# Performance work log

Hardware: AMD Instinct MI355X
Metric: run time of the kernel (lower is better)

Reference implementation:

```python
"""Hybrid diffusion / flow-matching backbone trunk: DEPTH post-norm (DeepNorm) layers over latent tokens with an un-noised context prefix.

Inputs:  x (BATCH, SEQ, D_MODEL) noisy latent tokens (flattened grid, row = t // GRID_W, col = t % GRID_W)
         c (BATCH, D_MODEL) conditioning vector, ctx (BATCH, CTX_LEN, D_MODEL) context tokens,
         c_ctx (D_MODEL,) learned modulation vector for context tokens, plus per-layer weights stacked on a leading DEPTH axis.
Output:  latent stream (BATCH, SEQ, D_MODEL).

Each layer: adaLN-modulated token-mixing sub-layer with three parallel branches (windowed GQA + sink,
differential attention, bidirectional gated DeltaNet) fed by one combined input projection, merged by
per-channel sigmoid gates, one output projection; then an adaLN-modulated gated ConvFFN. Both sub-layers
use x <- LayerNorm(alpha * x + gate * F(x)).
"""
import math
import jax
import jax.numpy as jnp
from jax import lax

D_MODEL = 2048
BATCH = 4
SEQ = 8192
DEPTH = 2

GRID_W = 64
CTX_LEN = 256
HEAD_DIM = 128
ROPE_THETA = 10000.0

WA_HEADS = 8
WA_KV_HEADS = 2
WINDOW = 128
WA_BLOCK = 128

DF_HEADS = 8
DF_QK_DIM = 64
DF_V_DIM = 2 * DF_QK_DIM
DF_Q_BLOCK = 128

DN_HEADS = 8
DN_DK = 128
DN_DV = 128
DN_CONV = 3
DN_CHUNK = 64

D_FF = 5632
FFN_CONV = 3

LN_EPS = 1e-6
RMS_EPS = 1e-6
DEEPNORM_ALPHA = (2 * DEPTH) ** 0.25
DEEPNORM_BETA = (8 * DEPTH) ** -0.25

WA_Q = WA_HEADS * HEAD_DIM
WA_KV = WA_KV_HEADS * HEAD_DIM
DF_QK = DF_HEADS * 2 * DF_QK_DIM
DF_V = DF_HEADS * DF_V_DIM
DN_QK = DN_HEADS * DN_DK
DN_V = DN_HEADS * DN_DV
DN_QKV = 2 * DN_QK + DN_V
IN_SPLITS = (WA_Q, WA_KV, WA_KV, DF_QK, DF_QK, DF_V, DN_QKV, DN_V, 2 * DN_HEADS, 2 * DN_HEADS, 3 * D_MODEL)
IN_WIDTH = sum(IN_SPLITS)

f32 = jnp.float32


def layer_norm(x, g=None, b=None):
    xf = x.astype(f32)
    mu = jnp.mean(xf, axis=-1, keepdims=True)
    var = jnp.mean(jnp.square(xf - mu), axis=-1, keepdims=True)
    y = (xf - mu) * lax.rsqrt(var + LN_EPS)
    if g is not None:
        y = y * g.astype(f32) + b.astype(f32)
    return y.astype(x.dtype)


def rms_norm(x, w):
    xf = x.astype(f32)
    return xf * lax.rsqrt(jnp.mean(jnp.square(xf), axis=-1, keepdims=True) + RMS_EPS) * w.astype(f32)


def l2_normalize(x):
    return x * lax.rsqrt(jnp.sum(jnp.square(x), axis=-1, keepdims=True) + 1e-6)


def ada_ln(x, shift, scale):
    return layer_norm(x) * (1 + scale[:, None]) + shift[:, None]


def dwconv_centred(x, w, b=None):
    k = w.shape[0]
    pad = k // 2
    n = x.shape[1]
    xp = jnp.pad(x, ((0, 0), (pad, pad), (0, 0)))
    y = xp[:, 0:n] * w[0]
    for i in range(1, k):
        y = y + xp[:, i:i + n] * w[i]
    return y if b is None else y + b


def axial_rope_tables(n, dim):
    rows = n // GRID_W
    row = jnp.repeat(jnp.arange(rows, dtype=f32), GRID_W)
    col = jnp.tile(jnp.arange(GRID_W, dtype=f32), rows)
    axis_dim = dim // 2
    inv_freq = ROPE_THETA ** (-jnp.arange(0, axis_dim, 2, dtype=f32) / axis_dim)
    ang_r = row[:, None] * inv_freq[None]
    ang_c = col[:, None] * inv_freq[None]
    ang = jnp.concatenate([ang_r, ang_r, ang_c, ang_c], axis=-1)
    return jnp.cos(ang), jnp.sin(ang)


def apply_axial_rope(x, cos, sin):
    x1, x2, x3, x4 = jnp.split(x.astype(f32), 4, axis=-1)
    rot = jnp.concatenate([-x2, x1, -x4, x3], axis=-1)
    return (x.astype(f32) * cos[:, None, :] + rot * sin[:, None, :]).astype(x.dtype)


def _in_split(p):
    offs, acc = [], 0
    for w in IN_SPLITS[:-1]:
        acc += w
        offs.append(acc)
    return jnp.split(p, offs, axis=-1)


def window_sink_attention(q, k, v, ck, cv, sink):
    bsz, n, h, d = q.shape
    g = h // WA_KV_HEADS
    nb = n // WA_BLOCK
    scale = d ** -0.5
    qb = q.reshape(bsz, nb, WA_BLOCK, WA_KV_HEADS, g, d)

    def band(t):
        tp = jnp.pad(t, ((0, 0), (WA_BLOCK, WA_BLOCK), (0, 0), (0, 0)))
        tp = tp.reshape(bsz, nb + 2, WA_BLOCK, WA_KV_HEADS, d)
        return jnp.concatenate([tp[:, :-2], tp[:, 1:-1], tp[:, 2:]], axis=2)

    kb, vb = band(k), band(v)
    s_loc = jnp.einsum('bnqkgd,bnjkd->bnkgqj', qb, kb).astype(f32) * scale
    qpos = jnp.arange(nb)[:, None] * WA_BLOCK + jnp.arange(WA_BLOCK)[None]
    kpos = jnp.arange(nb)[:, None] * WA_BLOCK - WA_BLOCK + jnp.arange(3 * WA_BLOCK)[None]
    kp = kpos[:, None, :]
    valid = (kp >= 0) & (kp < n) & (jnp.abs(kp - qpos[:, :, None]) <= WINDOW)
    s_loc = jnp.where(valid[None, :, None, None], s_loc, -jnp.inf)
    s_ctx = jnp.einsum('bnqkgd,bjkd->bnkgqj', qb, ck).astype(f32) * scale
    sink_b = sink.astype(f32).reshape(WA_KV_HEADS, g)[None, None, :, :, None, None]
    m = jnp.maximum(jnp.maximum(s_loc.max(-1, keepdims=True), s_ctx.max(-1, keepdims=True)), sink_b)
    p_loc = jnp.exp(s_loc - m)
    p_ctx = jnp.exp(s_ctx - m)
    inv_den = 1.0 / (p_loc.sum(-1, keepdims=True) + p_ctx.sum(-1, keepdims=True) + jnp.exp(sink_b - m))
    o = (jnp.einsum('bnkgqj,bnjkd->bnqkgd', p_loc * inv_den, vb.astype(f32))
         + jnp.einsum('bnkgqj,bjkd->bnqkgd', p_ctx * inv_den, cv.astype(f32)))
    return o.reshape(bsz, n, h * d)


def ctx_sink_attention(q, k, v, sink):
    bsz, L, h, d = q.shape
    g = h // WA_KV_HEADS
    qg = q.reshape(bsz, L, WA_KV_HEADS, g, d)
    s = jnp.einsum('bqkgd,bjkd->bkgqj', qg, k).astype(f32) * d ** -0.5
    sink_b = sink.astype(f32).reshape(WA_KV_HEADS, g)[None, :, :, None, None]
    m = jnp.maximum(s.max(-1, keepdims=True), sink_b)
    p = jnp.exp(s - m)
    p = p / (p.sum(-1, keepdims=True) + jnp.exp(sink_b - m))
    return jnp.einsum('bkgqj,bjkd->bqkgd', p, v.astype(f32)).reshape(bsz, L, h * d)


def diff_attend(q1, q2, k1, k2, v, lam):
    scale = q1.shape[-1] ** -0.5
    s1 = jnp.einsum('bqhd,bkhd->bhqk', q1, k1).astype(f32) * scale
    s2 = jnp.einsum('bqhd,bkhd->bhqk', q2, k2).astype(f32) * scale
    w = jax.nn.softmax(s1, axis=-1) - lam * jax.nn.softmax(s2, axis=-1)
    return jnp.einsum('bhqk,bkhd->bqhd', w, v.astype(f32))


def diff_attention_blocks(q1, q2, k1, k2, v, lam):
    bsz, n, h, dq = q1.shape
    nb = n // DF_Q_BLOCK

    def blocks(t):
        return jnp.moveaxis(t.reshape(bsz, nb, DF_Q_BLOCK, h, dq), 1, 0)

    o = lax.map(lambda qq: diff_attend(qq[0], qq[1], k1, k2, v, lam), (blocks(q1), blocks(q2)))
    return jnp.moveaxis(o, 0, 1).reshape(bsz, n, h, v.shape[-1])


def diff_post(o, subln, lam_init):
    bsz, n = o.shape[:2]
    return (rms_norm(o, subln) * (1.0 - lam_init)).reshape(bsz, n, DF_V)


def gdn_prep(qkv, conv_w):
    qkv = jax.nn.silu(dwconv_centred(qkv, conv_w)).astype(f32)
    q, k, v = jnp.split(qkv, [DN_QK, 2 * DN_QK], axis=-1)
    bsz, n = q.shape[:2]
    q = l2_normalize(q.reshape(bsz, n, DN_HEADS, DN_DK)) * DN_DK ** -0.5
    k = l2_normalize(k.reshape(bsz, n, DN_HEADS, DN_DK))
    v = v.reshape(bsz, n, DN_HEADS, DN_DV)
    return q, k, v


def gdn_gates(a, b, a_log, dt_bias):
    bsz, n = a.shape[:2]
    a = a.astype(f32).reshape(bsz, n, 2, DN_HEADS)
    b = b.astype(f32).reshape(bsz, n, 2, DN_HEADS)
    g = -jnp.exp(a_log.astype(f32)) * jax.nn.softplus(a + dt_bias.astype(f32))
    return g, jax.nn.sigmoid(b)


def gated_delta_chunked(q, k, v, g, beta, s0, want_out):
    bsz, n, h, dk = k.shape
    dv = v.shape[-1]
    c = DN_CHUNK
    nc = n // c

    def chunks(t):
        return jnp.moveaxis(t.reshape((bsz, nc, c) + t.shape[2:]), 2, 3)

    qc, kc, vc, gc, bc = chunks(q), chunks(k), chunks(v), chunks(g), chunks(beta)
    gcum = jnp.cumsum(gc, axis=-1)
    tril = jnp.tril(jnp.ones((c, c), bool))
    tril_strict = jnp.tril(jnp.ones((c, c), bool), -1)
    decay = jnp.where(tril, jnp.exp(jnp.minimum(gcum[..., :, None] - gcum[..., None, :], 0.0)), 0.0)
    kb = kc * bc[..., None]
    m_low = jnp.where(tril_strict, jnp.einsum('bnhid,bnhjd->bnhij', kb, kc) * decay, 0.0)
    a_mat = m_low + jnp.eye(c, dtype=f32)
    rhs = jnp.concatenate([vc * bc[..., None], kb * jnp.exp(gcum)[..., None]], axis=-1)
    sol = lax.linalg.triangular_solve(a_mat, rhs, left_side=True, lower=True, unit_diagonal=True)
    u, w = sol[..., :dv], sol[..., dv:]
    kdec = kc * jnp.exp(gcum[..., -1:] - gcum)[..., None]
    glast = jnp.exp(gcum[..., -1])
    xs = (u, w, kdec, glast)
    if want_out:
        attn = jnp.einsum('bnhid,bnhjd->bnhij', qc, kc) * decay
        qg = qc * jnp.exp(gcum)[..., None]
        xs = xs + (attn, qg)
    xs = tuple(jnp.moveaxis(t, 1, 0) for t in xs)

    def step(s, inp):
        u_i, w_i, kdec_i, gl_i = inp[:4]
        v_new = u_i - jnp.einsum('bhcd,bhde->bhce', w_i, s)
        s_new = s * gl_i[..., None, None] + jnp.einsum('bhcd,bhce->bhde', kdec_i, v_new)
        o_i = None
        if want_out:
            attn_i, qg_i = inp[4:]
            o_i = jnp.einsum('bhcd,bhde->bhce', qg_i, s) + jnp.einsum('bhij,bhje->bhie', attn_i, v_new)
        return s_new, o_i

    s_final, o = lax.scan(step, s0, xs)
    if not want_out:
        return None, s_final
    o = jnp.moveaxis(jnp.moveaxis(o, 0, 1), 2, 3).reshape(bsz, n, h, dv)
    return o, s_final


def gdn_bidirectional(q, k, v, g, beta, s0, want_out):
    o_f, s_f = gated_delta_chunked(q, k, v, g[:, :, 0], beta[:, :, 0], s0[0], want_out)
    flip = lambda t: jnp.flip(t, axis=1)
    o_b, s_b = gated_delta_chunked(flip(q), flip(k), flip(v), flip(g[:, :, 1]), flip(beta[:, :, 1]), s0[1], want_out)
    o = o_f + flip(o_b) if want_out else None
    return o, (s_f, s_b)


def gdn_output(o, z, w):
    bsz, n = z.shape[:2]
    zf = z.astype(f32).reshape(bsz, n, DN_HEADS, DN_DV)
    return (rms_norm(o, w) * jax.nn.silu(zf)).reshape(bsz, n, DN_V)


def merge_branches(ya, yb, yc, gates, w_pa, w_pb, w_pc, w_o):
    dt = w_o.dtype
    ga, gb, gc = jnp.split(jax.nn.sigmoid(gates.astype(f32)), 3, axis=-1)
    m = ga * (ya.astype(dt) @ w_pa) + gb * (yb.astype(dt) @ w_pb) + gc * (yc.astype(dt) @ w_pc)
    return m.astype(dt) @ w_o


def mix_sublayer(hx, hc, rope_a, rope_d, layer, w_in, sink, lam_q1, lam_k1, lam_q2, lam_k2, df_subln,
                 dn_conv, dn_a_log, dn_dt_bias, dn_norm, w_pa, w_pb, w_pc, w_o, ctx_out):
    bsz, n, _ = hx.shape
    L = hc.shape[1]
    (qa, ka, va, qd, kd, vd, qkv_n, z_n, a_n, b_n, gates) = _in_split(hx @ w_in)
    (qa_c, ka_c, va_c, qd_c, kd_c, vd_c, qkv_nc, z_nc, a_nc, b_nc, gates_c) = _in_split(hc @ w_in)
    cos_a, sin_a = rope_a
    cos_d, sin_d = rope_d

    qa = apply_axial_rope(qa.reshape(bsz, n, WA_HEADS, HEAD_DIM), cos_a, sin_a)
    ka = apply_axial_rope(ka.reshape(bsz, n, WA_KV_HEADS, HEAD_DIM), cos_a, sin_a)
    va = va.reshape(bsz, n, WA_KV_HEADS, HEAD_DIM)
    ka_c = ka_c.reshape(bsz, L, WA_KV_HEADS, HEAD_DIM)
    va_c = va_c.reshape(bsz, L, WA_KV_HEADS, HEAD_DIM)
    ya = window_sink_attention(qa, ka, va, ka_c, va_c, sink)

    lam_init = 0.8 - 0.6 * math.exp(-0.3 * layer)
    lam = (jnp.exp(jnp.sum(lam_q1.astype(f32) * lam_k1.astype(f32)))
           - jnp.exp(jnp.sum(lam_q2.astype(f32) * lam_k2.astype(f32))) + lam_init)
    qd = qd.reshape(bsz, n, DF_HEADS, 2, DF_QK_DIM)
    kd = kd.reshape(bsz, n, DF_HEADS, 2, DF_QK_DIM)
    qd_c = qd_c.reshape(bsz, L, DF_HEADS, 2, DF_QK_DIM)
    kd_c = kd_c.reshape(bsz, L, DF_HEADS, 2, DF_QK_DIM)
    vd_c = vd_c.reshape(bsz, L, DF_HEADS, DF_V_DIM)
    q1 = apply_axial_rope(qd[:, :, :, 0], cos_d, sin_d)
    q2 = apply_axial_rope(qd[:, :, :, 1], cos_d, sin_d)
    k1 = jnp.concatenate([kd_c[:, :, :, 0], apply_axial_rope(kd[:, :, :, 0], cos_d, sin_d)], axis=1)
    k2 = jnp.concatenate([kd_c[:, :, :, 1], apply_axial_rope(kd[:, :, :, 1], cos_d, sin_d)], axis=1)
    v_all = jnp.concatenate([vd_c, vd.reshape(bsz, n, DF_HEADS, DF_V_DIM)], axis=1)
    yb = diff_post(diff_attention_blocks(q1, q2, k1, k2, v_all, lam), df_subln, lam_init)

    zero = jnp.zeros((bsz, DN_HEADS, DN_DK, DN_DV), f32)
    qn_c, kn_c, vn_c = gdn_prep(qkv_nc, dn_conv)
    g_c, beta_c = gdn_gates(a_nc, b_nc, dn_a_log, dn_dt_bias)
    on_c, s_ctx = gdn_bidirectional(qn_c, kn_c, vn_c, g_c, beta_c, (zero, zero), ctx_out)
    qn, kn, vn = gdn_prep(qkv_n, dn_conv)
    g_n, beta_n = gdn_gates(a_n, b_n, dn_a_log, dn_dt_bias)
    on, _ = gdn_bidirectional(qn, kn, vn, g_n, beta_n, s_ctx, True)
    yc = gdn_output(on, z_n, dn_norm)

    out_x = merge_branches(ya, yb, yc, gates, w_pa, w_pb, w_pc, w_o)
    if not ctx_out:
        return out_x, None
    ya_c = ctx_sink_attention(qa_c.reshape(bsz, L, WA_HEADS, HEAD_DIM), ka_c, va_c, sink)
    yb_c = diff_post(diff_attend(qd_c[:, :, :, 0], qd_c[:, :, :, 1], kd_c[:, :, :, 0], kd_c[:, :, :, 1], vd_c, lam),
                     df_subln, lam_init)
    yc_c = gdn_output(on_c, z_nc, dn_norm)
    out_c = merge_branches(ya_c, yb_c, yc_c, gates_c, w_pa, w_pb, w_pc, w_o)
    return out_x, out_c


def conv_ffn(h, w_up, conv_w, conv_b, w_down):
    u = dwconv_centred(h @ w_up, conv_w, conv_b)
    a, b = jnp.split(u, 2, axis=-1)
    return (jax.nn.silu(a) * b) @ w_down


def setup_inputs(seed: int = 0) -> dict:
    key = jax.random.key(seed)
    ks = jax.random.split(key, 32)
    cnt = [0]

    def nxt():
        cnt[0] += 1
        return ks[cnt[0] - 1]

    def nrm(shape, std):
        return jax.random.normal(nxt(), shape, f32) * std

    D = D_MODEL
    beta = DEEPNORM_BETA
    dt = jnp.exp(jax.random.uniform(nxt(), (DEPTH, 2, DN_HEADS), f32, math.log(1e-3), math.log(1e-1)))
    a_log = jnp.log(jax.random.uniform(nxt(), (DEPTH, 2, DN_HEADS), f32, 1.0, 16.0))
    return {
        'x': nrm((BATCH, SEQ, D), 1.0),
        'c': nrm((BATCH, D), 1.0),
        'ctx': nrm((BATCH, CTX_LEN, D), 1.0),
        'c_ctx': nrm((D,), 1.0),
        'w_mod': nrm((DEPTH, D, 6 * D), D ** -0.5),
        'b_mod': nrm((DEPTH, 6 * D), 0.01),
        'w_in': nrm((DEPTH, D, IN_WIDTH), D ** -0.5),
        'wa_sink': nrm((DEPTH, WA_HEADS), 1.0),
        'df_lam_q1': nrm((DEPTH, DF_QK_DIM), 0.1),
        'df_lam_k1': nrm((DEPTH, DF_QK_DIM), 0.1),
        'df_lam_q2': nrm((DEPTH, DF_QK_DIM), 0.1),
        'df_lam_k2': nrm((DEPTH, DF_QK_DIM), 0.1),
        'df_subln': 1.0 + nrm((DEPTH, DF_V_DIM), 0.02),
        'dn_conv': nrm((DEPTH, DN_CONV, DN_QKV), DN_CONV ** -0.5),
        'dn_a_log': a_log,
        'dn_dt_bias': dt + jnp.log(-jnp.expm1(-dt)),
        'dn_norm': 1.0 + nrm((DEPTH, DN_DV), 0.02),
        'w_branch_a': nrm((DEPTH, WA_Q, D), WA_Q ** -0.5 * beta),
        'w_branch_b': nrm((DEPTH, DF_V, D), DF_V ** -0.5 * beta),
        'w_branch_c': nrm((DEPTH, DN_V, D), DN_V ** -0.5 * beta),
        'w_o': nrm((DEPTH, D, D), D ** -0.5 * beta),
        'ln1_g': 1.0 + nrm((DEPTH, D), 0.02),
        'ln1_b': nrm((DEPTH, D), 0.01),
        'w_up': nrm((DEPTH, D, 2 * D_FF), D ** -0.5),
        'ffn_conv_w': nrm((DEPTH, FFN_CONV, 2 * D_FF), FFN_CONV ** -0.5),
        'ffn_conv_b': nrm((DEPTH, 2 * D_FF), 0.01),
        'w_down': nrm((DEPTH, D_FF, D), D_FF ** -0.5 * beta),
        'ln2_g': 1.0 + nrm((DEPTH, D), 0.02),
        'ln2_b': nrm((DEPTH, D), 0.01),
    }


def reference(x, c, ctx, c_ctx, w_mod, b_mod, w_in, wa_sink, df_lam_q1, df_lam_k1, df_lam_q2, df_lam_k2,
              df_subln, dn_conv, dn_a_log, dn_dt_bias, dn_norm, w_branch_a, w_branch_b, w_branch_c, w_o,
              ln1_g, ln1_b, w_up, ffn_conv_w, ffn_conv_b, w_down, ln2_g, ln2_b):
    n = x.shape[1]
    rope_a = axial_rope_tables(n, HEAD_DIM)
    rope_d = axial_rope_tables(n, DF_QK_DIM)
    cc = c_ctx[None]
    cx = ctx
    for l in range(DEPTH):
        ctx_out = l < DEPTH - 1
        mx = jnp.split(jax.nn.silu(c) @ w_mod[l] + b_mod[l], 6, axis=-1)
        mc = jnp.split(jax.nn.silu(cc) @ w_mod[l] + b_mod[l], 6, axis=-1)
        hx = ada_ln(x, mx[0], mx[1])
        hc = ada_ln(cx, mc[0], mc[1])
        ox, oc = mix_sublayer(hx, hc, rope_a, rope_d, l, w_in[l], wa_sink[l], df_lam_q1[l], df_lam_k1[l],
                              df_lam_q2[l], df_lam_k2[l], df_subln[l], dn_conv[l], dn_a_log[l], dn_dt_bias[l],
                              dn_norm[l], w_branch_a[l], w_branch_b[l], w_branch_c[l], w_o[l], ctx_out)
        x = layer_norm(DEEPNORM_ALPHA * x + mx[2][:, None] * ox, ln1_g[l], ln1_b[l])
        fx = conv_ffn(ada_ln(x, mx[3], mx[4]), w_up[l], ffn_conv_w[l], ffn_conv_b[l], w_down[l])
        x = layer_norm(DEEPNORM_ALPHA * x + mx[5][:, None] * fx, ln2_g[l], ln2_b[l])
        if ctx_out:
            cx = layer_norm(DEEPNORM_ALPHA * cx + mc[2][:, None] * oc, ln1_g[l], ln1_b[l])
            fc = conv_ffn(ada_ln(cx, mc[3], mc[4]), w_up[l], ffn_conv_w[l], ffn_conv_b[l], w_down[l])
            cx = layer_norm(DEEPNORM_ALPHA * cx + mc[5][:, None] * fc, ln2_g[l], ln2_b[l])
    return x
```

## Files before the change

kernel.hip:

```cpp
#include <hip/hip_runtime.h>
#include <cstdio>
#include <cstdint>
#include <cmath>
namespace pg8 {
#define PG8_LAS __attribute__((address_space(3)))
typedef unsigned short bf16_t;
typedef short bf16x8 __attribute__((ext_vector_type(8)));
typedef float f32x4 __attribute__((ext_vector_type(4)));
typedef unsigned u32x4 __attribute__((ext_vector_type(4)));
constexpr int BM = 256, BK = 64, HALF = 128, HTB = HALF * BK * 2  , STAGE_BYTES = 8 * HTB, NXCD = 8, WGM = 8;

__host__ __device__ __forceinline__ int lds_byte(int r, int c) { const int st = (r >> 4) * 2 + (c >> 5), rr = r & 15, cc = c & 31, ob = rr * 64 + cc * 2; return st * 1024 + (ob ^ (((ob >> 9) & 1) << 5)); }
__host__ __device__ __forceinline__ void stage_rc(int b, int& R, int& C) { const int st = b / 1024, sb = b % 1024, swz = sb ^ (((sb >> 9) & 1) << 5); R = (st >> 1) * 16 + swz / 64; C = (st & 1) * 32 + (swz % 64) / 2; }
__host__ __device__ __forceinline__ int perm32(int rho) { const int n = rho >> 4, i = rho & 15; return 8 * (i >> 2) + 4 * n + (i & 3); }

struct Unit { int pm, pn; };
struct Gemm { const bf16_t* A; const bf16_t* Bt; int M, N, K, lda; };

struct StaticOrder {
    int nM, nN, nwg, G, c;
    __host__ __device__ void init(int M, int N, int G_, int c_) { nM = M / BM; nN = N / BM; nwg = nM * nN; G = G_; c = c_; }
    __host__ __device__ bool next(int i, Unit& u) const {
        const long L = (long)i * G + c; if (L >= nwg) return false;
        int wgid = (int)L; { const int q = nwg / NXCD, r = nwg % NXCD, xcd = wgid % NXCD, off = wgid / NXCD; wgid = (xcd < r ? xcd * (q + 1) : r * (q + 1) + (xcd - r) * q) + off; }
        const int nig = WGM * nN, gid = wgid / nig, fm = gid * WGM, gsz = (nM - fm) < WGM ? (nM - fm) : WGM;
        u.pm = fm + ((wgid % nig) % gsz); u.pn = (wgid % nig) / gsz; return true;
    }
    __device__ __forceinline__ void a_ready(const Unit&) const {}
    __device__ __forceinline__ void done(const Unit&) const {}
};
struct LatentOrder : StaticOrder {
    __host__ __device__ void init(int N, int G_, int c_) { StaticOrder::init(64 * BM, N, G_, c_); }
    __host__ __device__ bool next(int i, Unit& u) const { if (!StaticOrder::next(i, u)) return false; u.pm += 1 + (u.pm >= 32 ? 1 : 0); return true; }
};


__device__ __forceinline__ unsigned cvt_pk_bf16(float lo, float hi) { unsigned r; asm volatile("v_cvt_pk_bf16_f32 %0, %1, %2" : "=v"(r) : "v"(lo), "v"(hi)); return r; }
__device__ __forceinline__ float bf_lo(unsigned w) { return __uint_as_float(w << 16); }
__device__ __forceinline__ float bf_hi(unsigned w) { return __uint_as_float(w & 0xffff0000u); }
__device__ __forceinline__ float sigm(float x) { return 1.0f / (1.0f + __expf(-x)); }

struct EpiF32 {
    static constexpr bool PERM = false, AFTER_DRAIN = false;
    float* C; int ldc;
    __device__ __forceinline__ void operator()(const f32x4 (&acc)[2][2][4][2], const Unit& u, int wr, int wc, int fr, int fq) const {
        const int row0 = u.pm * BM + wr * 64 + fr, col0 = u.pn * BM + wc * 32 + 4 * fq;
#pragma unroll
        for (int ai = 0; ai < 2; ++ai)
#pragma unroll
            for (int m = 0; m < 4; ++m) { float* rowp = C + (size_t)(row0 + ai * HALF + m * 16) * ldc + col0;
#pragma unroll
                for (int bj = 0; bj < 2; ++bj)
#pragma unroll
                    for (int n = 0; n < 2; ++n) *(f32x4*)(rowp + bj * HALF + n * 16) = acc[ai][bj][m][n]; }
    }
};
struct EpiBf16 {
    static constexpr bool PERM = true, AFTER_DRAIN = false;
    bf16_t* O; int ldc;
    __device__ __forceinline__ void operator()(const f32x4 (&acc)[2][2][4][2], const Unit& u, int wr, int wc, int fr, int fq) const {
        const int row0 = u.pm * BM + wr * 64 + fr, col0 = u.pn * BM + wc * 32 + 8 * fq;
#pragma unroll
        for (int ai = 0; ai < 2; ++ai)
#pragma unroll
            for (int m = 0; m < 4; ++m) { bf16_t* rowp = O + (size_t)(row0 + ai * HALF + m * 16) * ldc + col0;
#pragma unroll
                for (int bj = 0; bj < 2; ++bj) { const f32x4 v0 = acc[ai][bj][m][0], v1 = acc[ai][bj][m][1];
                    u32x4 w; w.x = cvt_pk_bf16(v0[0], v0[1]); w.y = cvt_pk_bf16(v0[2], v0[3]); w.z = cvt_pk_bf16(v1[0], v1[1]); w.w = cvt_pk_bf16(v1[2], v1[3]);
                    *(u32x4*)(rowp + bj * HALF) = w; } }
    }
};
template <int MODE> struct EpiMerge {
    static constexpr bool PERM = true, AFTER_DRAIN = false;
    const bf16_t* G; int ldg; float* TOT; bf16_t* Mo; int ldc;
    __device__ __forceinline__ void operator()(const f32x4 (&acc)[2][2][4][2], const Unit& u, int wr, int wc, int fr, int fq) const {
        asm volatile("" : "+v"(fr), "+v"(fq));
        const int row0 = u.pm * BM + wr * 64 + fr, col0 = u.pn * BM + wc * 32 + 8 * fq;
#pragma unroll
        for (int ai = 0; ai < 2; ++ai)
#pragma unroll
            for (int m = 0; m < 4; ++m) { const size_t row = (size_t)(row0 + ai * HALF + m * 16);
#pragma unroll
                for (int bj = 0; bj < 2; ++bj) { const int col = col0 + bj * HALF;
                    const u32x4 gw = *(const u32x4*)(G + row * ldg + col);
                    f32x4 g0 = (f32x4){bf_lo(gw.x), bf_hi(gw.x), bf_lo(gw.y), bf_hi(gw.y)}, g1 = (f32x4){bf_lo(gw.z), bf_hi(gw.z), bf_lo(gw.w), bf_hi(gw.w)};
                    f32x4 v0 = acc[ai][bj][m][0] * g0, v1 = acc[ai][bj][m][1] * g1;
                    float* tp = TOT + row * ldc + col;
                    if (MODE >= 1) { v0 += *(const f32x4*)tp; v1 += *(const f32x4*)(tp + 4); }
                    if (MODE <= 1) { *(f32x4*)tp = v0; *(f32x4*)(tp + 4) = v1; }
                    else { u32x4 w; w.x = cvt_pk_bf16(v0[0], v0[1]); w.y = cvt_pk_bf16(v0[2], v0[3]); w.z = cvt_pk_bf16(v1[0], v1[1]); w.w = cvt_pk_bf16(v1[2], v1[3]);
                        *(u32x4*)(Mo + row * ldc + col) = w; } }
                asm volatile("" ::: "memory"); }
    }
};
struct EpiInProj {
    static constexpr bool PERM = true, AFTER_DRAIN = false;
    bf16_t* P; int ldp; float* AB; const float* ropeA; const float* ropeD; const float* a_log; const float* dt_bias; float sA, sD;
    __device__ __forceinline__ void operator()(const f32x4 (&acc)[2][2][4][2], const Unit& u, int wr, int wc, int fr, int fq) const {
        asm volatile("" : "+v"(fr), "+v"(fq));
        const int pn = u.pn, tib = u.pm % 33; const bool is_ctx = (tib == 0);
        const int row0 = u.pm * BM + wr * 64 + fr, t0 = tib * 256 - 256 + wr * 64 + fr, cl = wc * 32 + 8 * fq;
        int type; float scale = 1.f;
        if (pn <= 3) { type = 1; scale = sA; } else if (pn == 4) type = 1; else if (pn == 5) type = 0; else if (pn <= 9) { type = 2; scale = sD; } else if (pn <= 13) type = 2;
        else if (pn <= 33) type = 0; else if (pn <= 57) type = 3; else type = 4;
        if (type == 4) {
            if (wc == 0) {
                const int c = 8 * fq;
#pragma unroll
                for (int ai = 0; ai < 2; ++ai)
#pragma unroll
                    for (int m = 0; m < 4; ++m) { const size_t row = (size_t)(row0 + ai * HALF + m * 16); f32x4 v0 = acc[ai][0][m][0], v1 = acc[ai][0][m][1]; float o[8] = {v0[0], v0[1], v0[2], v0[3], v1[0], v1[1], v1[2], v1[3]};
#pragma unroll
                        for (int k = 0; k < 8; ++k) { if (c < 16) { const float x = o[k] + dt_bias[c + k]; const float sp = fmaxf(x, 0.f) + log1pf(__expf(-fabsf(x))); o[k] = -__expf(a_log[c + k]) * sp; } else o[k] = sigm(o[k]); }
                        *(f32x4*)(AB + row * 32 + c) = (f32x4){o[0], o[1], o[2], o[3]}; *(f32x4*)(AB + row * 32 + c + 4) = (f32x4){o[4], o[5], o[6], o[7]}; }
            }
            return;
        }
#pragma unroll
        for (int ai = 0; ai < 2; ++ai)
#pragma unroll
            for (int m = 0; m < 4; ++m) { const size_t row = (size_t)(row0 + ai * HALF + m * 16); const int t = t0 + ai * HALF + m * 16;
#pragma unroll
                for (int bj = 0; bj < 2; ++bj) { const int c = cl + bj * HALF; f32x4 v0 = acc[ai][bj][m][0], v1 = acc[ai][bj][m][1];
                    if ((type == 1 || type == 2) && !is_ctx) {
                        const float* tab;
                        if (type == 1) { const int p0 = (c & 127) >> 1; const int pos = (p0 >= 32) ? (t & 63) : (t >> 6); tab = ropeA + (pos * 32 + (p0 & 31)) * 2; }
                        else { const int p0 = (c & 63) >> 1; const int pos = (p0 >= 16) ? (t & 63) : (t >> 6); tab = ropeD + (pos * 16 + (p0 & 15)) * 2; }
                        const f32x4 cs0 = *(const f32x4*)tab, cs1 = *(const f32x4*)(tab + 4);
                        f32x4 r0, r1;
                        r0[0] = v0[0] * cs0[0] - v0[1] * cs0[1]; r0[1] = v0[1] * cs0[0] + v0[0] * cs0[1]; r0[2] = v0[2] * cs0[2] - v0[3] * cs0[3]; r0[3] = v0[3] * cs0[2] + v0[2] * cs0[3];
                        r1[0] = v1[0] * cs1[0] - v1[1] * cs1[1]; r1[1] = v1[1] * cs1[0] + v1[0] * cs1[1]; r1[2] = v1[2] * cs1[2] - v1[3] * cs1[3]; r1[3] = v1[3] * cs1[2] + v1[2] * cs1[3];
                        v0 = r0; v1 = r1;
                    }
                    if (type == 3) {
#pragma unroll
                        for (int k = 0; k < 4; ++k) { v0[k] = sigm(v0[k]); v1[k] = sigm(v1[k]); } }
                    v0 = v0 * scale; v1 = v1 * scale;
                    u32x4 w; w.x = cvt_pk_bf16(v0[0], v0[1]); w.y = cvt_pk_bf16(v0[2], v0[3]); w.z = cvt_pk_bf16(v1[0], v1[1]); w.w = cvt_pk_bf16(v1[2], v1[3]);
                    *(u32x4*)(P + row * ldp + pn * BM + c) = w; }
                asm volatile("" ::: "memory"); }
    }
};

template <class Epi, class Sched, bool ALIGN_EPI = false, bool SP2 = false>
__device__ __forceinline__ void gemm_phase(PG8_LAS unsigned char* lds, const Gemm g, const Sched& S, const Epi& E) {
    int tid_ = threadIdx.x; asm volatile("" : "+v"(tid_));
    const int tid = tid_, wid = __builtin_amdgcn_readfirstlane(tid >> 6), lane = tid & 63, wr = wid >> 2, wc = wid & 3, fr = lane & 15, fq = lane >> 4;
    const int K = g.K, nt = K / BK;
    unsigned voffA[2], voffB[2];
#pragma unroll
    for (int i = 0; i < 2; ++i) { int R, C; stage_rc(tid * 16 + i * 8192, R, C); const int Rb = Epi::PERM ? ((R & ~31) + perm32(R & 31)) : R;
        voffA[i] = (unsigned)(R * g.lda + C) * 2u; voffB[i] = (unsigned)(Rb * K + C) * 2u; }
    const size_t kstep = (size_t)(BK * 2);
    const size_t hstepB = (size_t)HALF * K * 2, hstepA = (size_t)HALF * g.lda * 2;
    const size_t tstepA = 2 * hstepA, tstepB = 2 * hstepB;
    const unsigned ldsw = (unsigned)wid * 1024u;
    const int aoff = lds_byte(wr * 64 + fr, fq * 8), boff = lds_byte(wc * 32 + fr, fq * 8);
#define PG8_SA(b, h) (((b) * 2 + (h)) * HTB)
#define PG8_SB(b, h) ((4 + (b) * 2 + (h)) * HTB)
#define PG8_STAGE(bufoff, gbase, voff) do { _Pragma("unroll") for (int _i = 0; _i < 2; ++_i) \
        __builtin_amdgcn_global_load_lds((const unsigned*)((const char*)(gbase) + (voff)[_i]), (PG8_LAS unsigned*)(lds + (bufoff) + ldsw + _i * 8192), 16, 0, 0); } while (0)
#define PG8_LDA(dst, b, h) do { _Pragma("unroll") for (int m = 0; m < 4; ++m) _Pragma("unroll") for (int k = 0; k < 2; ++k) dst[m][k] = *(const PG8_LAS bf16x8*)(lds + PG8_SA(b, h) + aoff + m * 2048 + k * 1024); } while (0)
#define PG8_LDB(dst, b, h) do { _Pragma("unroll") for (int n = 0; n < 2; ++n) _Pragma("unroll") for (int k = 0; k < 2; ++k) dst[n][k] = *(const PG8_LAS bf16x8*)(lds + PG8_SB(b, h) + boff + n * 2048 + k * 1024); } while (0)
#define PG8_MMA(ai, bj, At, Bt) do { __builtin_amdgcn_s_setprio(1); _Pragma("unroll") for (int m = 0; m < 4; ++m) _Pragma("unroll") for (int n = 0; n < 2; ++n) _Pragma("unroll") for (int k = 0; k < 2; ++k) \
        acc[ai][bj][m][n] = __builtin_amdgcn_mfma_f32_16x16x32_bf16(Bt[n][k], At[m][k], acc[ai][bj][m][n], 0, 0, 0); __builtin_amdgcn_s_setprio(0); } while (0)
#define PG8_WAIT_V(n) asm volatile("s_waitcnt vmcnt(" #n ")" ::: "memory")
#define PG8_WAIT_L(n) asm volatile("s_waitcnt lgkmcnt(" #n ")" ::: "memory")
#define PG8_BAR __builtin_amdgcn_s_barrier()
#define PG8_SCHED __builtin_amdgcn_sched_barrier(0)
    Unit cur, nxt; int ui = 0;
    if (!S.next(0, cur)) return;
    f32x4 acc[2][2][4][2];
#pragma unroll
    for (int a = 0; a < 2; ++a)
#pragma unroll
        for (int b = 0; b < 2; ++b)
#pragma unroll
            for (int m = 0; m < 4; ++m)
#pragma unroll
                for (int n = 0; n < 2; ++n) acc[a][b][m][n] = (f32x4){0.f, 0.f, 0.f, 0.f};
    bf16x8 At[4][2], B0[2][2], B1[2][2];
    const char* cA = (const char*)g.A + (size_t)cur.pm * tstepA; const char* cB = (const char*)g.Bt + (size_t)cur.pn * tstepB;
    S.a_ready(cur);
    if constexpr (SP2) {
        PG8_STAGE(PG8_SB(0, 0), cB, voffB); PG8_STAGE(PG8_SB(0, 1), cB + hstepB, voffB); PG8_STAGE(PG8_SA(0, 0), cA, voffA); PG8_STAGE(PG8_SA(0, 1), cA + hstepA, voffA);
        if (wr == 1) PG8_BAR;
        PG8_WAIT_V(2); PG8_BAR;
        PG8_STAGE(PG8_SB(1, 0), cB + kstep, voffB); PG8_STAGE(PG8_SA(1, 0), cA + kstep, voffA); PG8_STAGE(PG8_SB(1, 1), cB + hstepB + kstep, voffB);
        PG8_WAIT_V(6); PG8_BAR;
    } else {
        PG8_STAGE(PG8_SB(0, 0), cB, voffB); PG8_STAGE(PG8_SA(0, 0), cA, voffA); PG8_STAGE(PG8_SB(0, 1), cB + hstepB, voffB); PG8_STAGE(PG8_SA(0, 1), cA + hstepA, voffA);
        if (wr == 1) PG8_BAR;
        PG8_WAIT_V(4); PG8_BAR;
        PG8_STAGE(PG8_SB(1, 0), cB + kstep, voffB); PG8_STAGE(PG8_SA(1, 0), cA + kstep, voffA); PG8_STAGE(PG8_SB(1, 1), cB + hstepB + kstep, voffB);
        PG8_WAIT_V(6); PG8_BAR;
    }
    for (;;) {
        const bool has_next = S.next(ui + 1, nxt);
        const char* nA = has_next ? (const char*)g.A + (size_t)nxt.pm * tstepA : cA; const char* nB = has_next ? (const char*)g.Bt + (size_t)nxt.pn * tstepB : cB;
        for (int t = 0; t < nt; t += 2) {
            const bool last = (t == nt - 2);
            const char* a1 = cA + (size_t)(t + 1) * kstep;
            const char* a2 = last ? nA : cA + (size_t)(t + 2) * kstep; const char* b2 = last ? nB : cB + (size_t)(t + 2) * kstep;
            const char* a3 = a2 + kstep; const char* b3 = b2 + kstep;
            if (last && has_next) S.a_ready(nxt);
            if constexpr (SP2) {
            PG8_LDB(B0, 0, 0); PG8_LDB(B1, 0, 1); PG8_SCHED; PG8_LDA(At, 0, 0); PG8_STAGE(PG8_SA(1, 1), a1 + hstepA, voffA);
            PG8_WAIT_V(8); PG8_WAIT_L(0); PG8_BAR; PG8_MMA(0, 0, At, B0); PG8_MMA(0, 1, At, B1); PG8_BAR; PG8_SCHED;
            PG8_LDA(At, 0, 1); PG8_STAGE(PG8_SB(0, 0), b2, voffB); PG8_STAGE(PG8_SB(0, 1), b2 + hstepB, voffB); PG8_STAGE(PG8_SA(0, 0), a2, voffA);
            PG8_WAIT_V(8); PG8_WAIT_L(0); PG8_BAR; PG8_MMA(1, 0, At, B0); PG8_MMA(1, 1, At, B1); PG8_BAR; PG8_SCHED;
            PG8_LDB(B0, 1, 0); PG8_LDB(B1, 1, 1); PG8_SCHED; PG8_LDA(At, 1, 0); PG8_STAGE(PG8_SA(0, 1), a2 + hstepA, voffA);
            PG8_WAIT_V(8); PG8_WAIT_L(0); PG8_BAR; PG8_MMA(0, 0, At, B0); PG8_MMA(0, 1, At, B1); PG8_BAR; PG8_SCHED;
            PG8_LDA(At, 1, 1); PG8_STAGE(PG8_SB(1, 0), b3, voffB); PG8_STAGE(PG8_SB(1, 1), b3 + hstepB, voffB); PG8_STAGE(PG8_SA(1, 0), a3, voffA);
            PG8_WAIT_V(8); PG8_WAIT_L(0); PG8_BAR; PG8_MMA(1, 0, At, B0); PG8_MMA(1, 1, At, B1); PG8_BAR; PG8_SCHED;
            } else {
            PG8_LDB(B0, 0, 0); PG8_SCHED; PG8_LDA(At, 0, 0); PG8_STAGE(PG8_SA(1, 1), a1 + hstepA, voffA);
            PG8_WAIT_L(8); PG8_BAR; PG8_WAIT_L(0); PG8_MMA(0, 0, At, B0); PG8_BAR; PG8_SCHED;
            PG8_LDB(B1, 0, 1); PG8_STAGE(PG8_SB(0, 0), b2, voffB);
            PG8_BAR; PG8_WAIT_L(0); PG8_MMA(0, 1, At, B1); PG8_BAR;
            PG8_LDA(At, 0, 1); PG8_STAGE(PG8_SA(0, 0), a2, voffA);
            PG8_BAR; PG8_WAIT_L(0); PG8_MMA(1, 0, At, B0); PG8_BAR; PG8_SCHED;
            PG8_STAGE(PG8_SB(0, 1), b2 + hstepB, voffB);
            PG8_WAIT_V(6); PG8_BAR; PG8_MMA(1, 1, At, B1); PG8_BAR;
            PG8_LDB(B0, 1, 0); PG8_SCHED; PG8_LDA(At, 1, 0); PG8_STAGE(PG8_SA(0, 1), a2 + hstepA, voffA);
            PG8_WAIT_L(8); PG8_BAR; PG8_WAIT_L(0); PG8_MMA(0, 0, At, B0); PG8_BAR; PG8_SCHED;
            PG8_LDB(B1, 1, 1); PG8_STAGE(PG8_SB(1, 0), b3, voffB);
            PG8_BAR; PG8_WAIT_L(0); PG8_MMA(0, 1, At, B1); PG8_BAR;
            PG8_LDA(At, 1, 1); PG8_STAGE(PG8_SA(1, 0), a3, voffA);
            PG8_BAR; PG8_WAIT_L(0); PG8_MMA(1, 0, At, B0); PG8_BAR; PG8_SCHED;
            PG8_STAGE(PG8_SB(1, 1), b3 + hstepB, voffB);
            PG8_WAIT_V(6); PG8_BAR; PG8_MMA(1, 1, At, B1); PG8_BAR;
            }
        }
        if constexpr (ALIGN_EPI) { if (wr == 0) PG8_BAR; }
        if constexpr (!Epi::AFTER_DRAIN) { E(acc, cur, wr, wc, fr, fq); S.done(cur); }
        if (!has_next) break;
#pragma unroll
        for (int a = 0; a < 2; ++a)
#pragma unroll
            for (int b = 0; b < 2; ++b)
#pragma unroll
                for (int m = 0; m < 4; ++m)
#pragma unroll
                    for (int n = 0; n < 2; ++n) acc[a][b][m][n] = (f32x4){0.f, 0.f, 0.f, 0.f};
        cur = nxt; cA = nA; cB = nB; ++ui;
        if constexpr (ALIGN_EPI) { if (wr == 1) PG8_BAR; }
    }
    PG8_WAIT_V(0);
    if constexpr (!ALIGN_EPI) { if (wr == 0) PG8_BAR; }
    PG8_BAR;
    if constexpr (Epi::AFTER_DRAIN) { E.fused(acc, cur, wr, wc, fr, fq, lds, wid, lane); S.done(cur); }
#undef PG8_SA
#undef PG8_SB
#undef PG8_STAGE
#undef PG8_LDA
#undef PG8_LDB
#undef PG8_MMA
#undef PG8_WAIT_V
#undef PG8_WAIT_L
#undef PG8_BAR
#undef PG8_SCHED
}
}

constexpr int DM = 2048, NBATCH = 4, SEQ = 8192, CTXL = 256, RB = CTXL + SEQ  , HB = 2  , HR = HB * RB  ;
constexpr int DFF = 5632, NUP = 2 * DFF, NMOD = 6 * DM, NCH = RB / 64  ;
constexpr int LDP = 14848;
constexpr int NWIN = 15104, INW = 14880;
constexpr int C_QA = 0, C_KA = 1024, C_VA = 1280, C_QD = 1536, C_KD = 2560, C_VD = 3584, C_QKV = 4608, C_Z = 7680, C_G = 8704;
constexpr float LN_EPS = 1e-6f, DN_ALPHA = 1.41421356237f  , LOG2E = 1.4426950408889634f;
constexpr int NWAVES = 8, NTHR = 512;
constexpr size_t MiB = 1u << 20;
constexpr size_t WS_CTL = 0, CTL_ZERO_BYTES = 1 * MiB;
constexpr size_t WS_MOD = 1 * MiB;
constexpr size_t WS_ROPEA = WS_MOD + 512 * 1024, WS_ROPED = WS_ROPEA + 32768, WS_LAM = WS_ROPED + 16384;
constexpr size_t WS_CX = 2 * MiB;
constexpr size_t WS_WIN = 10 * MiB, WS_WPA = 69 * MiB, WS_WPB = 73 * MiB, WS_WPC = 77 * MiB, WS_WO = 81 * MiB, WS_WUP = 89 * MiB, WS_WDN = 133 * MiB;
constexpr size_t WS_H = 155 * MiB;
constexpr size_t WS_AB = 221 * MiB;
constexpr size_t WS_GL = WS_AB + 5 * MiB / 2;
constexpr size_t WS_P = 224 * MiB;
constexpr size_t WS_G = 703 * MiB;
constexpr size_t GU_BYTES = 73728, GU_W = 0, GU_QG = 16384, GU_KD = 32768, GU_AT = 49152, GU_U = 57344;
constexpr size_t WS_END = WS_G + 297 * MiB;
constexpr size_t WS_TOT = WS_G, WS_M = WS_G + 132 * MiB, WS_OX = WS_P, WS_U = WS_P, WS_ACT = WS_G, WS_FX = WS_P;
static_assert((size_t)HR * LDP * 2 <= 479 * MiB && (size_t)4224 * GU_BYTES <= 297 * MiB && (size_t)HR * NUP * 2 <= 479 * MiB && (size_t)HR * DFF * 2 <= 297 * MiB, "d_ws map");
constexpr size_t WS_TRASH = 512 * 1024;
constexpr int CW_BAR = 4096, CW_Q = 16384;
constexpr int RING_BYTES = 131072, LDSCTL_OFF = RING_BYTES, LDS_BYTES = 147456;

#define GAS __attribute__((address_space(1)))
#define LAS __attribute__((address_space(3)))
typedef unsigned short bf16_t;
typedef short bf16x8 __attribute__((ext_vector_type(8)));
typedef short s16x4 __attribute__((ext_vector_type(4)));
typedef float f32x4 __attribute__((ext_vector_type(4)));
typedef float f32x2 __attribute__((ext_vector_type(2)));
typedef float f32x16 __attribute__((ext_vector_type(16)));
typedef unsigned u32x4 __attribute__((ext_vector_type(4)));
typedef unsigned u32x2 __attribute__((ext_vector_type(2)));
using pg8::cvt_pk_bf16; using pg8::bf_lo; using pg8::bf_hi; using pg8::sigm;
__device__ __forceinline__ float wave_sum(float v) {
#pragma unroll
    for (int o = 1; o < 64; o <<= 1) v += __shfl_xor(v, o);
    return v;
}
__device__ __forceinline__ int tid_opaque() { int t = threadIdx.x; asm volatile("" : "+v"(t)); return t; }
__device__ __forceinline__ float silu_f(float x) { return x / (1.0f + __expf(-x)); }
__device__ __forceinline__ int crow(int r, int hi) { return (r & 3) + 8 * (r >> 2) + 4 * hi; }
__device__ __forceinline__ bf16x8 pack8(float a0, float a1, float a2, float a3, float a4, float a5, float a6, float a7) {
    u32x4 w; w.x = cvt_pk_bf16(a0, a1); w.y = cvt_pk_bf16(a2, a3); w.z = cvt_pk_bf16(a4, a5); w.w = cvt_pk_bf16(a6, a7); return __builtin_bit_cast(bf16x8, w); }
typedef short v4i16_t __attribute__((ext_vector_type(4)));
__device__ __forceinline__ s16x4 lds_tr(LAS const unsigned char* p) { return __builtin_bit_cast(s16x4, __builtin_amdgcn_ds_read_tr16_b64_v4i16((LAS v4i16_t*)p)); }
#define MFMA32(a, b, c) __builtin_amdgcn_mfma_f32_32x32x16_bf16((a), (b), (c), 0, 0, 0)

#define XB_TMO      128
#define XB_XCNT(j)  (256  + 64 * (j))
#define XB_XSUB(j)  (1280 + 64 * (j))
#define XB_XGEN(j)  (2304 + 64 * (j))
#define XB_TOP      3328
#define XB_TOPGEN   3392
#define XCD_BAR_WORDS 3456
#define XB_SPIN_CAP (1u << 18)

__device__ __forceinline__ unsigned xb_ld(unsigned* p)              { return __hip_atomic_load(p, __ATOMIC_RELAXED, __HIP_MEMORY_SCOPE_AGENT); }
__device__ __forceinline__ unsigned xb_add(unsigned* p, unsigned v) { return __hip_atomic_fetch_add(p, v, __ATOMIC_RELAXED, __HIP_MEMORY_SCOPE_AGENT); }
__device__ __forceinline__ unsigned xb_xcc_id() { return (unsigned)__builtin_amdgcn_s_getreg((3 << 11) | 20) & 0xFu; }
#define XB_SPIN(cond, bar) do { unsigned _sp = 0; while (cond) { __builtin_amdgcn_s_sleep(1); \
    if ((++_sp & 255u) == 0u) { if (xb_ld(&(bar)[XB_TMO])) break; if (_sp > XB_SPIN_CAP) { atomicAdd(&(bar)[XB_TMO], 1u); break; } } } } while (0)

struct XcdBarrier {
    unsigned* bar; unsigned x;
    volatile LAS unsigned* st;
};

__device__ __forceinline__ XcdBarrier xcd_barrier_post(unsigned* bar, volatile LAS unsigned* st) {
    XcdBarrier b; b.bar = bar; b.x = xb_xcc_id(); b.st = st;
    if (threadIdx.x == 0) (void)xb_add(&bar[XB_XCNT(b.x)], 1u);
    return b;
}
__device__ __forceinline__ void xcd_barrier_complete(unsigned* bar, unsigned x, unsigned& nloc, unsigned& nx) {
    const unsigned G = gridDim.x * gridDim.y * gridDim.z;
    unsigned sum, cnt, mine, sp = 0u;
    for (;;) {
        sum = 0u; cnt = 0u; mine = 0u;
#pragma unroll
        for (unsigned j = 0; j < 16; ++j) { const unsigned c = xb_ld(&bar[XB_XCNT(j)]); sum += c; cnt += (c > 0u) ? 1u : 0u; mine = (j == x) ? c : mine; }
        if (sum == G) break;
        __builtin_amdgcn_s_sleep(1);
        if ((++sp & 255u) == 0u) { if (xb_ld(&bar[XB_TMO])) break; if (sp > XB_SPIN_CAP) { atomicAdd(&bar[XB_TMO], 1u); break; } }
    }
    nloc = mine > 0u ? mine : 1u; nx = cnt > 0u ? cnt : 1u;
}

__device__ __forceinline__ void xcd_barrier(const XcdBarrier& b) {
    asm volatile("s_waitcnt vmcnt(0)" ::: "memory");
    __syncthreads();
    if (threadIdx.x == 0) {
        unsigned* bar = b.bar;
        __builtin_amdgcn_s_waitcnt(0);
        unsigned nloc = b.st[0], nx = b.st[1];
        if (nloc == 0u) { xcd_barrier_complete(bar, b.x, nloc, nx); b.st[0] = nloc; b.st[1] = nx; }
        const unsigned old = xb_add(&bar[XB_XSUB(b.x)], 1u);
        const unsigned gen = old / nloc;
        if (old + 1u == (gen + 1u) * nloc) {
            __builtin_amdgcn_fence(__ATOMIC_RELEASE, "agent");
            asm volatile("s_waitcnt vmcnt(0)" ::: "memory");
            const unsigned og = xb_add(&bar[XB_TOP], 1u);
            const unsigned tg = og / nx;
            if (og + 1u == (tg + 1u) * nx) xb_add(&bar[XB_TOPGEN], 1u);
            else XB_SPIN(xb_ld(&bar[XB_TOPGEN]) == tg, bar);
            __builtin_amdgcn_fence(__ATOMIC_ACQUIRE, "agent");
            xb_add(&bar[XB_XGEN(b.x)], 1u);
            asm volatile("s_waitcnt vmcnt(0)" ::: "memory");
        } else {
            XB_SPIN(xb_ld(&bar[XB_XGEN(b.x)]) == gen, bar);
            __builtin_amdgcn_fence(__ATOMIC_ACQUIRE, "agent");
            asm volatile("s_waitcnt vmcnt(0)" ::: "memory");
        }
    }
    __syncthreads();
}
struct Args { const float* in[29]; float* out; unsigned char* ws; int ph_lo, ph_hi; };
enum { I_X = 0, I_C, I_CTX, I_CCTX, I_WMOD, I_BMOD, I_WIN, I_SINK, I_LQ1, I_LK1, I_LQ2, I_LK2, I_SUBLN, I_DNCONV, I_ALOG, I_DTB, I_DNNORM, I_WPA, I_WPB, I_WPC, I_WO, I_LN1G, I_LN1B, I_WUP, I_FCW, I_FCB, I_WDN, I_LN2G, I_LN2B };

__device__ __forceinline__ void ph_prologue(const Args& A, LAS unsigned char* lds) {
    const int tid = tid_opaque(), lane = tid & 63, wave = tid >> 6, G = gridDim.x, bid = blockIdx.x;
    const int gt = bid * NTHR + tid, NT = G * NTHR;
    float* ropeA = (float*)(A.ws + WS_ROPEA); float* ropeD = (float*)(A.ws + WS_ROPED); float* LAM = (float*)(A.ws + WS_LAM); float* MOD = (float*)(A.ws + WS_MOD);
    for (int e = gt; e < 128 * 32; e += NT) { const int pos = e >> 5, f = e & 31; const float inv = powf(10000.0f, -(float)(2 * f) / 64.0f); const float ang = (float)pos * inv; ropeA[2 * e] = cosf(ang); ropeA[2 * e + 1] = sinf(ang); }
    for (int e = gt; e < 128 * 16; e += NT) { const int pos = e >> 4, f = e & 15; const float inv = powf(10000.0f, -(float)(2 * f) / 32.0f); const float ang = (float)pos * inv; ropeD[2 * e] = cosf(ang); ropeD[2 * e + 1] = sinf(ang); }
    if (gt < 2) { const int l = gt; float s1 = 0.f, s2 = 0.f;
        for (int i = 0; i < 64; ++i) { s1 += A.in[I_LQ1][l * 64 + i] * A.in[I_LK1][l * 64 + i]; s2 += A.in[I_LQ2][l * 64 + i] * A.in[I_LK2][l * 64 + i]; }
        const float lam_init = 0.8f - 0.6f * expf(-0.3f * (float)l); LAM[2 * l] = expf(s1) - expf(s2) + lam_init; LAM[2 * l + 1] = 1.0f - lam_init; }
    LAS float* sc = (LAS float*)lds;
    LAS float* red = (LAS float*)(lds + 40960);
    for (int e = tid; e < 5 * 2048; e += NTHR) { const int idx = e >> 11, k = e & 2047; const float v = (idx < 4) ? A.in[I_C][idx * 2048 + k] : A.in[I_CCTX][k]; sc[e] = silu_f(v); }
    __syncthreads();
    for (int u = bid; u < 192; u += G) {
        const int l = u / 96, n0 = (u % 96) * 128;
        const float* W = A.in[I_WMOD] + (size_t)l * 2048 * NMOD + n0 + 2 * lane;
        float acc[5][2];
#pragma unroll
        for (int i = 0; i < 5; ++i) { acc[i][0] = 0.f; acc[i][1] = 0.f; }
        const int k0 = wave * 256;
#pragma unroll 4
        for (int k = k0; k < k0 + 256; ++k) { const f32x2 w = *(const f32x2*)(W + (size_t)k * NMOD);
#pragma unroll
            for (int i = 0; i < 5; ++i) { const float s = sc[i * 2048 + k]; acc[i][0] += s * w.x; acc[i][1] += s * w.y; } }
#pragma unroll
        for (int i = 0; i < 5; ++i) { red[(wave * 5 + i) * 128 + 2 * lane] = acc[i][0]; red[(wave * 5 + i) * 128 + 2 * lane + 1] = acc[i][1]; }
        __syncthreads();
        for (int e = tid; e < 640; e += NTHR) { const int idx = e >> 7, n = e & 127; float s = 0.f;
#pragma unroll
            for (int w = 0; w < 8; ++w) s += red[(w * 5 + idx) * 128 + n];
            MOD[(size_t)(l * 5 + idx) * NMOD + n0 + n] = s + A.in[I_BMOD][l * NMOD + n0 + n]; }
        __syncthreads();
    }
}
__device__ __forceinline__ int win_src(int n) {
    if (n < 1280) { const int j = n & 127, p = j >> 1, s = j & 1; const int dim = (p < 32) ? (s * 32 + p) : (64 + s * 32 + (p - 32)); return (n & ~127) + dim; }
    if (n < 1536) return n;
    if (n < 3584) { const int j = n & 63, p = j >> 1, s = j & 1; const int dim = (p < 16) ? (s * 16 + p) : (32 + s * 16 + (p - 16)); return (n & ~63) + dim; }
    if (n < 8704) return n;
    if (n < 14848) return n + 32;
    if (n < 14880) return n - 14848 + 8704;
    return -1;
}
template <int MODE> __device__ __forceinline__ void transpose_item(const float* W, int K, int N, bf16_t* WT, LAS float* scr, int kb, int nb, int lane) {
    const int k0 = 64 * kb, n0 = 32 * nb, nn = n0 + (lane & 31);
    const int sc = (MODE == 1) ? win_src(nn) : nn;
    const float* src = W + (size_t)(k0 + (lane >> 5)) * N + (sc >= 0 ? sc : 0);
#pragma unroll 8
    for (int i = 0; i < 32; ++i) { const float v = src[(size_t)(2 * i) * N]; scr[(2 * i + (lane >> 5)) * 33 + (lane & 31)] = (sc >= 0) ? v : 0.f; }
    asm volatile("s_waitcnt lgkmcnt(0)" ::: "memory");
    const int c = lane & 7;
#pragma unroll
    for (int j = 0; j < 4; ++j) { const int n = (lane >> 3) + 8 * j; const LAS float* s = scr + (8 * c) * 33 + n;
        u32x4 o; o.x = cvt_pk_bf16(s[0 * 33], s[1 * 33]); o.y = cvt_pk_bf16(s[2 * 33], s[3 * 33]); o.z = cvt_pk_bf16(s[4 * 33], s[5 * 33]); o.w = cvt_pk_bf16(s[6 * 33], s[7 * 33]);
        *(u32x4*)(WT + (size_t)(n0 + n) * K + k0 + 8 * c) = o; }
    asm volatile("s_waitcnt lgkmcnt(0)" ::: "memory");
}
__device__ __forceinline__ void ph_weights(const Args& A, LAS unsigned char* lds, int l) {
    const int tid = tid_opaque(), lane = tid & 63, wave = tid >> 6, G = gridDim.x, bid = blockIdx.x;
    LAS float* scr = (LAS float*)(lds + wave * 8448);
    unsigned char* ws = A.ws;
    constexpr int I0 = 32 * 472, I1 = 16 * 64, I2 = 32 * 64, I3 = 32 * 352, I4 = 88 * 64, NIT = I0 + 3 * I1 + I2 + I3 + I4;
    for (int it = bid * NWAVES + wave; it < NIT; it += G * NWAVES) {
        int r = it;
        if (r < I0) { transpose_item<1>(A.in[I_WIN] + (size_t)l * 2048 * INW, 2048, INW, (bf16_t*)(ws + WS_WIN), scr, r / 472, r % 472, lane); continue; } r -= I0;
        if (r < I1) { transpose_item<0>(A.in[I_WPA] + (size_t)l * 1024 * 2048, 1024, 2048, (bf16_t*)(ws + WS_WPA), scr, r / 64, r % 64, lane); continue; } r -= I1;
        if (r < I1) { transpose_item<0>(A.in[I_WPB] + (size_t)l * 1024 * 2048, 1024, 2048, (bf16_t*)(ws + WS_WPB), scr, r / 64, r % 64, lane); continue; } r -= I1;
        if (r < I1) { transpose_item<0>(A.in[I_WPC] + (size_t)l * 1024 * 2048, 1024, 2048, (bf16_t*)(ws + WS_WPC), scr, r / 64, r % 64, lane); continue; } r -= I1;
        if (r < I2) { transpose_item<0>(A.in[I_WO] + (size_t)l * 2048 * 2048, 2048, 2048, (bf16_t*)(ws + WS_WO), scr, r / 64, r % 64, lane); continue; } r -= I2;
        if (r < I3) { transpose_item<0>(A.in[I_WUP] + (size_t)l * 2048 * NUP, 2048, NUP, (bf16_t*)(ws + WS_WUP), scr, r / 352, r % 352, lane); continue; } r -= I3;
        transpose_item<0>(A.in[I_WDN] + (size_t)l * DFF * 2048, DFF, 2048, (bf16_t*)(ws + WS_WDN), scr, r / 64, r % 64, lane);
    }
}
__device__ __forceinline__ void row_src(const Args& A, int l, int half, int r, const float*& src, float*& dst, const float*& mod, bool& is_ctx) {
    const int bl = r / RB, tp = r - bl * RB, b = half * HB + bl; is_ctx = tp < CTXL;
    float* cx = (float*)(A.ws + WS_CX);
    dst = is_ctx ? cx + (size_t)(b * CTXL + tp) * DM : A.out + (size_t)(b * SEQ + tp - CTXL) * DM;
    if (l == 0) src = is_ctx ? A.in[I_CTX] + (size_t)(b * CTXL + tp) * DM : A.in[I_X] + (size_t)(b * SEQ + tp - CTXL) * DM; else src = dst;
    mod = (const float*)(A.ws + WS_MOD) + (size_t)(l * 5 + (is_ctx ? 4 : b)) * NMOD;
}
__device__ __forceinline__ void ln_stats(const f32x4 (&v)[8], float& mean, float& rstd) {
    float s = 0.f;
#pragma unroll
    for (int j = 0; j < 8; ++j) s += (v[j].x + v[j].y) + (v[j].z + v[j].w);
    mean = wave_sum(s) * (1.0f / DM); float q = 0.f;
#pragma unroll
    for (int j = 0; j < 8; ++j) { const f32x4 d = v[j] - mean; q += (d.x * d.x + d.y * d.y) + (d.z * d.z + d.w * d.w); }
    rstd = 1.0f / sqrtf(wave_sum(q) * (1.0f / DM) + LN_EPS);
}
__device__ __forceinline__ void ada_store(const f32x4 (&v)[8], float mean, float rstd, const float* shift, const float* scale, bf16_t* hrow, int lane) {
#pragma unroll
    for (int j = 0; j < 8; ++j) { const int e = (64 * j + lane) * 4; const f32x4 sh = *(const f32x4*)(shift + e), sc = *(const f32x4*)(scale + e);
        const f32x4 y = (v[j] - mean) * rstd * (sc + 1.0f) + sh; u32x2 w; w.x = cvt_pk_bf16(y.x, y.y); w.y = cvt_pk_bf16(y.z, y.w); *(u32x2*)(hrow + e) = w; }
}
__device__ __forceinline__ void ph_adaln(const Args& A, int l, int half) {
    const int tid = tid_opaque(), lane = tid & 63, gw = blockIdx.x * NWAVES + (tid >> 6), NGW = gridDim.x * NWAVES;
    bf16_t* H = (bf16_t*)(A.ws + WS_H);
    for (int r = gw; r < HR; r += NGW) {
        const float* src; float* dst; const float* mod; bool is_ctx; row_src(A, l, half, r, src, dst, mod, is_ctx);
        f32x4 v[8];
#pragma unroll
        for (int j = 0; j < 8; ++j) v[j] = *((const f32x4*)src + 64 * j + lane);
        float mean, rstd; ln_stats(v, mean, rstd);
        ada_store(v, mean, rstd, mod, mod + DM, H + (size_t)r * DM, lane);
    }
}
template <bool WITH_H> __device__ __forceinline__ void ph_resln(const Args& A, int l, int half, const float* Y, int gate_idx, const float* lng, const float* lnb, bool dry) {
    const int tid = tid_opaque(), lane = tid & 63, gw = blockIdx.x * NWAVES + (tid >> 6), NGW = gridDim.x * NWAVES;
    bf16_t* H = (bf16_t*)(A.ws + WS_H);
    for (int r = gw; r < HR; r += NGW) {
        const float* src; float* dst; const float* mod; bool is_ctx; row_src(A, l, half, r, src, dst, mod, is_ctx);
        if (is_ctx && l == 1) continue;
        if (!WITH_H) src = dst;
        if (dry) dst = (float*)(A.ws + WS_TRASH) + (tid >> 6) * DM;
        const float* gate = mod + gate_idx * DM; const float* yrow = Y + (size_t)r * DM;
        f32x4 v[8];
#pragma unroll
        for (int j = 0; j < 8; ++j) { const int e = 64 * j + lane; v[j] = *((const f32x4*)src + e) * DN_ALPHA + *((const f32x4*)gate + e) * *((const f32x4*)yrow + e); }
        float mean, rstd; ln_stats(v, mean, rstd);
#pragma unroll
        for (int j = 0; j < 8; ++j) { const int e = 64 * j + lane; v[j] = (v[j] - mean) * rstd * *((const f32x4*)lng + e) + *((const f32x4*)lnb + e); *((f32x4*)dst + e) = v[j]; }
        if (WITH_H) { ln_stats(v, mean, rstd); ada_store(v, mean, rstd, mod + 3 * DM, mod + 4 * DM, dry ? (bf16_t*)(A.ws + WS_TRASH) + 131072 + (tid >> 6) * DM : H + (size_t)r * DM, lane); }
    }
}
__device__ __forceinline__ void ph_convact(const Args& A, int l) {
    const int gt = blockIdx.x * NTHR + tid_opaque(), NT = gridDim.x * NTHR;
    const bf16_t* U = (const bf16_t*)(A.ws + WS_U); bf16_t* ACT = (bf16_t*)(A.ws + WS_ACT);
    const float* cw = A.in[I_FCW] + (size_t)l * 3 * NUP; const float* cb = A.in[I_FCB] + (size_t)l * NUP;
    constexpr int NVC = DFF / 8, NRB = HR / 32;
    for (int idx = gt; idx < NRB * NVC; idx += NT) {
        const int rbk = idx / NVC, vc = idx - rbk * NVC, r0 = rbk * 32, tp0 = r0 % RB;
        const bool first_start = (tp0 == 0 || tp0 == CTXL), last_end = (tp0 + 31 == CTXL - 1 || tp0 + 31 == RB - 1);
        const int ca = vc * 8, cbk = DFF + vc * 8;
        float wa[3][8], wb[3][8], ba[8], bb[8];
#pragma unroll
        for (int t = 0; t < 3; ++t) {
#pragma unroll
            for (int k = 0; k < 8; ++k) { wa[t][k] = cw[t * NUP + ca + k]; wb[t][k] = cw[t * NUP + cbk + k]; } }
#pragma unroll
        for (int k = 0; k < 8; ++k) { ba[k] = cb[ca + k]; bb[k] = cb[cbk + k]; }
        const u32x4 z4 = (u32x4){0u, 0u, 0u, 0u};
        u32x4 pa = z4, pb = z4, qa, qb, na, nb;
        if (!first_start) { pa = *(const u32x4*)(U + (size_t)(r0 - 1) * NUP + ca); pb = *(const u32x4*)(U + (size_t)(r0 - 1) * NUP + cbk); }
        qa = *(const u32x4*)(U + (size_t)r0 * NUP + ca); qb = *(const u32x4*)(U + (size_t)r0 * NUP + cbk);
        for (int r = 0; r < 32; ++r) {
            if (r == 31 && last_end) { na = z4; nb = z4; } else { na = *(const u32x4*)(U + (size_t)(r0 + r + 1) * NUP + ca); nb = *(const u32x4*)(U + (size_t)(r0 + r + 1) * NUP + cbk); }
            float o[8];
#pragma unroll
            for (int k = 0; k < 4; ++k) {
                const unsigned a0 = pa[k], a1 = qa[k], a2 = na[k], b0 = pb[k], b1 = qb[k], b2 = nb[k];
                const float xa0 = wa[0][2 * k] * bf_lo(a0) + wa[1][2 * k] * bf_lo(a1) + wa[2][2 * k] * bf_lo(a2) + ba[2 * k];
                const float xa1 = wa[0][2 * k + 1] * bf_hi(a0) + wa[1][2 * k + 1] * bf_hi(a1) + wa[2][2 * k + 1] * bf_hi(a2) + ba[2 * k + 1];
                const float xb0 = wb[0][2 * k] * bf_lo(b0) + wb[1][2 * k] * bf_lo(b1) + wb[2][2 * k] * bf_lo(b2) + bb[2 * k];
                const float xb1 = wb[0][2 * k + 1] * bf_hi(b0) + wb[1][2 * k + 1] * bf_hi(b1) + wb[2][2 * k + 1] * bf_hi(b2) + bb[2 * k + 1];
                o[2 * k] = silu_f(xa0) * xb0; o[2 * k + 1] = silu_f(xa1) * xb1; }
            u32x4 w; w.x = cvt_pk_bf16(o[0], o[1]); w.y = cvt_pk_bf16(o[2], o[3]); w.z = cvt_pk_bf16(o[4], o[5]); w.w = cvt_pk_bf16(o[6], o[7]);
            *(u32x4*)(ACT + (size_t)(r0 + r) * DFF + vc * 8) = w;
            pa = qa; pb = qb; qa = na; qb = nb;
        }
    }
}
__device__ __forceinline__ float max3f(float a, float b, float c) { float r; asm("v_max3_f32 %0, %1, %2, %3" : "=v"(r) : "v"(a), "v"(b), "v"(c)); return r; }
__device__ __forceinline__ float xhalf_max(float m) { auto rr = __builtin_amdgcn_permlane32_swap(__float_as_uint(m), __float_as_uint(m), false, false); float r; asm("v_max_f32_e32 %0, %1, %2" : "=v"(r) : "v"(__uint_as_float(rr[0])), "v"(__uint_as_float(rr[1]))); return r; }
__device__ __forceinline__ float xhalf_sum(float m) { auto rr = __builtin_amdgcn_permlane32_swap(__float_as_uint(m), __float_as_uint(m), false, false); return __uint_as_float(rr[0]) + __uint_as_float(rr[1]); }
template <int DQK>
__device__ __forceinline__ void attn_core(LAS unsigned char* lds, const bf16_t* Qrow, int kc0, const bf16_t* K0, const bf16_t* V0, int n0, const bf16_t* K1, const bf16_t* V1, int n1,
                                          bool mask1, int qpos, int k1pos0, f32x16 (&oT)[4], float& mref, float& lsum) {
    const int tid = tid_opaque(), lane = tid & 63, r32 = lane & 31, hi = lane >> 5, wave = __builtin_amdgcn_readfirstlane(tid >> 6);
    bf16x8 qf[DQK / 16];
#pragma unroll
    for (int d0 = 0; d0 < DQK / 16; ++d0) qf[d0] = *(const bf16x8*)(Qrow + d0 * 16 + hi * 8);
    const int c0 = 2 * wave, c1 = 2 * wave + 1;
    const size_t kg0 = (size_t)(lane ^ c0) * LDP + c0 * 8, kg1 = (size_t)(lane ^ c1) * LDP + c1 * 8;
    const size_t vg0 = (size_t)(16 * (c0 & 3) + (lane >> 2)) * LDP + (4 * (c0 >> 2) + (lane & 3)) * 8, vg1 = (size_t)(16 * (c1 & 3) + (lane >> 2)) * LDP + (4 * (c1 >> 2) + (lane & 3)) * 8;
    const int vd0 = 32768 + ((c0 >> 2) * 8 + 2 * (c0 & 3)) * 512, vd1 = 32768 + ((c1 >> 2) * 8 + 2 * (c1 & 3)) * 512;
#define AT_DMA_K(t, b) do { const bf16_t* kp_ = ((t) < n0) ? K0 + (size_t)(t) * 64 * LDP : K1 + (size_t)((t) - n0) * 64 * LDP; \
        __builtin_amdgcn_global_load_lds((const unsigned*)(kp_ + kg0), (LAS unsigned*)(lds + (b) * 16384 + c0 * 1024), 16, 0, 0); \
        __builtin_amdgcn_global_load_lds((const unsigned*)(kp_ + kg1), (LAS unsigned*)(lds + (b) * 16384 + c1 * 1024), 16, 0, 0); } while (0)
#define AT_DMA_V(t, b) do { const bf16_t* vp_ = ((t) < n0) ? V0 + (size_t)(t) * 64 * LDP : V1 + (size_t)((t) - n0) * 64 * LDP; \
        __builtin_amdgcn_global_load_lds((const unsigned*)(vp_ + vg0), (LAS unsigned*)(lds + (b) * 16384 + vd0), 16, 0, 0); \
        __builtin_amdgcn_global_load_lds((const unsigned*)(vp_ + vg1), (LAS unsigned*)(lds + (b) * 16384 + vd1), 16, 0, 0); } while (0)
    const int nt = n0 + n1;
    const int vbase = 32768 + (4 * hi + ((lane & 15) >> 2)) * 64 + ((lane >> 4) & 1) * 32 + (lane & 3) * 8;
#define AT_KLD(kb) do { kbo = (kb); if (DQK == 64) { _Pragma("unroll") for (int d0 = 0; d0 < 4; ++d0) { const int c_ = (kc0 >> 3) + 2 * d0 + hi; const int off_ = kbo + c_ * 1024 + ((r32 ^ c_) << 4); \
            kf[2 * d0] = *(LAS const bf16x8*)(lds + off_); kf[2 * d0 + 1] = *(LAS const bf16x8*)(lds + off_ + 512); } } } while (0)
#define AT_QK(P0, P1) do { _Pragma("unroll") for (int r_ = 0; r_ < 16; ++r_) { P0[r_] = 0.f; P1[r_] = 0.f; } \
        if (DQK == 64) { _Pragma("unroll") for (int d0 = 0; d0 < 4; ++d0) { P0 = MFMA32(kf[2 * d0], qf[d0], P0); P1 = MFMA32(kf[2 * d0 + 1], qf[d0], P1); } } \
        else { _Pragma("unroll") for (int d0 = 0; d0 < DQK / 16; ++d0) { const int c_ = (kc0 >> 3) + 2 * d0 + hi; const int off_ = kbo + c_ * 1024 + ((r32 ^ c_) << 4); \
            const bf16x8 a0_ = *(LAS const bf16x8*)(lds + off_), a1_ = *(LAS const bf16x8*)(lds + off_ + 512); P0 = MFMA32(a0_, qf[d0], P0); P1 = MFMA32(a1_, qf[d0], P1); } } } while (0)
    bf16x8 kf[8]; int kbo = 0;
    f32x16 pc0, pc1;
    AT_DMA_K(0, 0); AT_DMA_V(0, 0); if (nt > 1) AT_DMA_K(1, 1);
    asm volatile("s_waitcnt vmcnt(0)" ::: "memory"); __syncthreads();
    AT_KLD(0); AT_QK(pc0, pc1);
    __syncthreads();
    for (int t = 0; t < nt; ++t) {
        const int b = t & 1; const bool more1 = (t + 1 < nt), more2 = (t + 2 < nt);
        if (more2) AT_DMA_K(t + 2, b);
        if (more1) AT_DMA_V(t + 1, b ^ 1);
        if (more1) { AT_KLD((b ^ 1) * 16384); }
        if (mask1 && t >= n0) { const int kb = k1pos0 + (t - n0) * 64 + 4 * hi - qpos;
#pragma unroll
            for (int r = 0; r < 16; ++r) { const int dl = kb + (r & 3) + 8 * (r >> 2); if (dl > 128 || dl < -128) pc0[r] = -INFINITY; if (dl + 32 > 128 || dl + 32 < -128) pc1[r] = -INFINITY; } }
        float tm = max3f(pc0[0], pc1[0], pc0[1]), tm2 = max3f(pc1[1], pc0[2], pc1[2]);
#pragma unroll
        for (int r = 3; r < 15; r += 2) { tm = max3f(tm, pc0[r], pc1[r]); tm2 = max3f(tm2, pc0[r + 1], pc1[r + 1]); }
        tm = max3f(tm, pc0[15], pc1[15]); tm = max3f(tm, tm2, tm2);
        tm = xhalf_max(tm);
        if (__any(tm > mref + 8.0f)) { const float mn = fmaxf(mref, tm); const float al = __builtin_amdgcn_exp2f(mref - mn);
#pragma unroll
            for (int q = 0; q < 4; ++q) oT[q] = oT[q] * al;
            lsum *= al; mref = mn; }
        float rs = 0.f;
#pragma unroll
        for (int r = 0; r < 16; ++r) { pc0[r] = __builtin_amdgcn_exp2f(pc0[r] - mref); pc1[r] = __builtin_amdgcn_exp2f(pc1[r] - mref); rs += pc0[r] + pc1[r]; }
        lsum += rs;
        bf16x8 pw[4];
        pw[0] = pack8(pc0[0], pc0[1], pc0[2], pc0[3], pc0[4], pc0[5], pc0[6], pc0[7]); pw[1] = pack8(pc0[8], pc0[9], pc0[10], pc0[11], pc0[12], pc0[13], pc0[14], pc0[15]);
        pw[2] = pack8(pc1[0], pc1[1], pc1[2], pc1[3], pc1[4], pc1[5], pc1[6], pc1[7]); pw[3] = pack8(pc1[8], pc1[9], pc1[10], pc1[11], pc1[12], pc1[13], pc1[14], pc1[15]);
        LAS const unsigned char* vt = lds + b * 16384 + vbase;
        s16x4 va[4], vc[4];
#define AT_VRD(dst, g) do { LAS const unsigned char* p_ = vt + (((g) >> 1) * 8 + 4 * ((g) & 1)) * 512; dst[0] = lds_tr(p_); dst[1] = lds_tr(p_ + 512); dst[2] = lds_tr(p_ + 1024); dst[3] = lds_tr(p_ + 1536); } while (0)
#define AT_PV(src, g) do { oT[(g) >> 1] = MFMA32(((bf16x8){src[0][0], src[0][1], src[0][2], src[0][3], src[1][0], src[1][1], src[1][2], src[1][3]}), pw[2 * ((g) & 1)], oT[(g) >> 1]); \
        oT[(g) >> 1] = MFMA32(((bf16x8){src[2][0], src[2][1], src[2][2], src[2][3], src[3][0], src[3][1], src[3][2], src[3][3]}), pw[2 * ((g) & 1) + 1], oT[(g) >> 1]); } while (0)
        AT_VRD(va, 0);
        if (more1) { AT_QK(pc0, pc1); }
        __builtin_amdgcn_sched_barrier(0);
        AT_VRD(vc, 1); __builtin_amdgcn_sched_barrier(0); AT_PV(va, 0); __builtin_amdgcn_sched_barrier(0);
        AT_VRD(va, 2); __builtin_amdgcn_sched_barrier(0); AT_PV(vc, 1); __builtin_amdgcn_sched_barrier(0);
        AT_VRD(vc, 3); __builtin_amdgcn_sched_barrier(0); AT_PV(va, 2); __builtin_amdgcn_sched_barrier(0);
        AT_VRD(va, 4); __builtin_amdgcn_sched_barrier(0); AT_PV(vc, 3); __builtin_amdgcn_sched_barrier(0);
        AT_VRD(vc, 5); __builtin_amdgcn_sched_barrier(0); AT_PV(va, 4); __builtin_amdgcn_sched_barrier(0);
        AT_VRD(va, 6); __builtin_amdgcn_sched_barrier(0); AT_PV(vc, 5); __builtin_amdgcn_sched_barrier(0);
        AT_VRD(vc, 7); __builtin_amdgcn_sched_barrier(0); AT_PV(va, 6); __builtin_amdgcn_sched_barrier(0);
        AT_PV(vc, 7);
#undef AT_VRD
#undef AT_PV
        asm volatile("s_waitcnt vmcnt(0)" ::: "memory");
        __syncthreads();
    }
#undef AT_DMA_K
#undef AT_DMA_V
#undef AT_QK
#undef AT_KLD
}
__device__ __forceinline__ void attn_store(bf16_t* orow, const f32x16 (&o)[4], int hi) {
#pragma unroll
    for (int q = 0; q < 4; ++q)
#pragma unroll
        for (int g = 0; g < 4; ++g) { u32x2 w; w.x = cvt_pk_bf16(o[q][4 * g], o[q][4 * g + 1]); w.y = cvt_pk_bf16(o[q][4 * g + 2], o[q][4 * g + 3]); *(u32x2*)(orow + 32 * q + 8 * g + 4 * hi) = w; }
}
__device__ __forceinline__ void attnA_unit(const Args& A, LAS unsigned char* lds, int l, int bl, int nb, int pr, bool ctxq, bool dry) {
    const int tid = tid_opaque(), lane = tid & 63, r32 = lane & 31, hi = lane >> 5, wave = __builtin_amdgcn_readfirstlane(tid >> 6);
    bf16_t* P = (bf16_t*)(A.ws + WS_P);
    const int head = 2 * pr + (wave >> 2), kvh = pr >> 1, qloc = nb * 128 + 32 * (wave & 3) + r32;
    const size_t brow = (size_t)bl * RB;
    const size_t qrow = brow + (ctxq ? 0 : CTXL) + qloc;
    const bf16_t* Kc = P + brow * LDP + C_KA + kvh * 128; const bf16_t* Vc = P + brow * LDP + C_VA + kvh * 128;
    int ks = 128 * (nb - 1), ke = 128 * (nb + 2); if (ks < 0) ks = 0; if (ke > SEQ) ke = SEQ;
    const int n1 = ctxq ? 0 : (ke - ks) / 64;
    f32x16 oT[4];
#pragma unroll
    for (int q = 0; q < 4; ++q)
#pragma unroll
        for (int r = 0; r < 16; ++r) oT[q][r] = 0.f;
    float mref = -INFINITY, lsum = 0.f;
    attn_core<128>(lds, P + qrow * LDP + C_QA + head * 128, 0, Kc, Vc, 4, Kc + (size_t)(CTXL + ks) * LDP, Vc + (size_t)(CTXL + ks) * LDP, n1, true, qloc, ks, oT, mref, lsum);
    const float sk = A.in[I_SINK][l * 8 + head] * LOG2E;
    const float mf = fmaxf(mref, sk), sc = __builtin_amdgcn_exp2f(mref - mf);
    lsum = xhalf_sum(lsum);
    const float f = sc / (lsum * sc + __builtin_amdgcn_exp2f(sk - mf));
#pragma unroll
    for (int q = 0; q < 4; ++q) oT[q] = oT[q] * f;
    attn_store(dry ? (bf16_t*)(A.ws + WS_TRASH) + tid * 128 : P + qrow * LDP + C_QA + head * 128, oT, hi);
}
__device__ __forceinline__ void attnB_unit(const Args& A, LAS unsigned char* lds, int l, int bl, int h, int qb, bool ctxq, bool dry) {
    const int tid = tid_opaque(), lane = tid & 63, r32 = lane & 31, hi = lane >> 5, wave = __builtin_amdgcn_readfirstlane(tid >> 6);
    bf16_t* P = (bf16_t*)(A.ws + WS_P);
    const int sub = wave >> 2;
    const size_t brow = (size_t)bl * RB;
    const size_t qrow = brow + (ctxq ? 0 : CTXL) + qb * 128 + 32 * (wave & 3) + r32;
    const bf16_t* Kc = P + brow * LDP + C_KD + h * 128; const bf16_t* Vc = P + brow * LDP + C_VD + h * 128;
    f32x16 oT[4];
#pragma unroll
    for (int q = 0; q < 4; ++q)
#pragma unroll
        for (int r = 0; r < 16; ++r) oT[q][r] = 0.f;
    float mref = -INFINITY, lsum = 0.f;
    attn_core<64>(lds, P + qrow * LDP + C_QD + h * 128 + sub * 64, sub * 64, Kc, Vc, ctxq ? 4 : NCH, Kc, Vc, 0, false, 0, 0, oT, mref, lsum);
    lsum = xhalf_sum(lsum);
    const float inv = 1.0f / lsum;
    LAS float* xch = (LAS float*)lds + (wave & 3) * 4096;
    if (sub == 1) {
#pragma unroll
        for (int q = 0; q < 4; ++q)
#pragma unroll
            for (int r = 0; r < 16; ++r) xch[(q * 16 + r) * 64 + lane] = oT[q][r] * inv;
    }
    __syncthreads();
    if (sub == 0) {
        const float lam = ((const float*)(A.ws + WS_LAM))[2 * l], post = ((const float*)(A.ws + WS_LAM))[2 * l + 1];
        float ss = 0.f;
#pragma unroll
        for (int q = 0; q < 4; ++q)
#pragma unroll
            for (int r = 0; r < 16; ++r) { const float v = oT[q][r] * inv - lam * xch[(q * 16 + r) * 64 + lane]; oT[q][r] = v; ss += v * v; }
        ss = xhalf_sum(ss);
        const float rn = post / sqrtf(ss * (1.0f / 128.0f) + 1e-6f);
        const float* sw = A.in[I_SUBLN] + l * 128;
#pragma unroll
        for (int q = 0; q < 4; ++q)
#pragma unroll
            for (int r = 0; r < 16; ++r) oT[q][r] *= rn * sw[32 * q + 8 * (r >> 2) + 4 * hi + (r & 3)];
        attn_store(dry ? (bf16_t*)(A.ws + WS_TRASH) + tid * 128 : P + qrow * LDP + C_QD + h * 128, oT, hi);
    }
    __syncthreads();
}
__device__ __forceinline__ void ph_attention(const Args& A, LAS unsigned char* lds, int l, int half, int it, bool dry) {
    const int tid = tid_opaque();
    unsigned* ctr = (unsigned*)(A.ws + WS_CTL) + CW_Q + 64 * (2 * it + (dry ? 1 : 0));
    volatile LAS int* qw = (volatile LAS int*)(lds + LDSCTL_OFF + 64);
    constexpr int NB_ = HB * 8 * 64, NA_ = HB * 64 * 4, NBC_ = HB * 8 * 2, NAC_ = HB * 2 * 4;
    const int ntot = NB_ + NA_ + (l == 0 ? NBC_ + NAC_ : 0);
    for (;;) {
        if (tid == 0) *qw = (int)__hip_atomic_fetch_add(ctr, 1u, __ATOMIC_RELAXED, __HIP_MEMORY_SCOPE_AGENT);
        __syncthreads();
        int u = *qw;
        __syncthreads();
        if (u >= ntot) break;
        if (u < NB_) { attnB_unit(A, lds, l, u >> 9, (u >> 6) & 7, u & 63, false, dry); continue; } u -= NB_;
        if (u < NA_) { attnA_unit(A, lds, l, u >> 8, (u >> 2) & 63, u & 3, false, dry); continue; } u -= NA_;
        if (u < NBC_) { attnB_unit(A, lds, l, u >> 4, (u >> 1) & 7, u & 1, true, dry); continue; } u -= NBC_;
        attnA_unit(A, lds, l, u >> 3, (u >> 2) & 1, u & 3, true, dry);
    }
}
constexpr int GL_QN = 0, GL_KN = 17408, GL_RHS = 34816, GL_MM = 100352, GL_GC = 117760, GL_BETA = 118016, GL_EG = 118272, GL_DK = 118528, GPITCH = 272;
__device__ __forceinline__ void gdn_intra_unit(const Args& A, LAS unsigned char* lds, int l, int bl, int ch, int h, int d) {
    const int tid_ = tid_opaque();
    const int tid = tid_, lane = tid & 63, r32 = lane & 31, hi = lane >> 5, wave = __builtin_amdgcn_readfirstlane(tid >> 6);
    const bf16_t* P = (const bf16_t*)(A.ws + WS_P); const float* AB = (const float*)(A.ws + WS_AB);
    const int uidx = ((bl * NCH + ch) * 8 + h) * 2 + d;
    unsigned char* rec = A.ws + WS_G + (size_t)uidx * GU_BYTES;
    const size_t R0 = (size_t)bl * RB + ch * 64;
    LAS float* GC = (LAS float*)(lds + GL_GC); LAS float* BETA = (LAS float*)(lds + GL_BETA); LAS float* EG = (LAS float*)(lds + GL_EG); LAS float* DKS = (LAS float*)(lds + GL_DK);
    LAS float* RHS = (LAS float*)(lds + GL_RHS); LAS float* MM = (LAS float*)(lds + GL_MM);
    if (wave == 0) {
        const size_t row = R0 + (d ? 63 - lane : lane);
        float g = AB[row * 32 + d * 8 + h]; const float be = AB[row * 32 + 16 + d * 8 + h];
#pragma unroll
        for (int o = 1; o < 64; o <<= 1) { const float t = __shfl_up(g, o); if (lane >= o) g += t; }
        const float glast = __shfl(g, 63);
        GC[lane] = g; BETA[lane] = be; EG[lane] = __expf(g); DKS[lane] = __expf(glast - g);
        if (lane == 0) ((float*)(A.ws + WS_GL))[uidx] = __expf(glast);
    }
    __syncthreads();
    {
        const int i = tid >> 3, sub = tid & 7, c = d ? 63 - i : i;
        const int tp = ch * 64 + c;
        const bool has_prev = !(tp == 0 || tp == CTXL), has_next = !(tp == CTXL - 1 || tp == RB - 1);
        const bf16_t* xr = P + (R0 + c) * LDP + C_QKV + h * 128 + sub * 16;
        const float* cw = A.in[I_DNCONV] + (size_t)l * 3 * 3072 + h * 128 + sub * 16;
        const float be = BETA[i], eg = EG[i];
#pragma unroll
        for (int mat = 0; mat < 3; ++mat) {
            const bf16_t* xm = xr + mat * 1024; const float* wm = cw + mat * 1024;
            float y[16];
            const u32x4 z4 = (u32x4){0u, 0u, 0u, 0u};
#pragma unroll
            for (int hf = 0; hf < 2; ++hf) {
                const u32x4 xc = *(const u32x4*)(xm + hf * 8);
                const u32x4 xp = has_prev ? *(const u32x4*)(xm - LDP + hf * 8) : z4;
                const u32x4 xn = has_next ? *(const u32x4*)(xm + LDP + hf * 8) : z4;
#pragma unroll
                for (int k = 0; k < 4; ++k) { const int e = hf * 8 + 2 * k;
                    const float v0 = wm[e] * bf_lo(xp[k]) + wm[3072 + e] * bf_lo(xc[k]) + wm[6144 + e] * bf_lo(xn[k]);
                    const float v1 = wm[e + 1] * bf_hi(xp[k]) + wm[3072 + e + 1] * bf_hi(xc[k]) + wm[6144 + e + 1] * bf_hi(xn[k]);
                    y[e] = silu_f(v0); y[e + 1] = silu_f(v1); }
            }
            if (mat < 2) {
                float ss = 0.f;
#pragma unroll
                for (int e = 0; e < 16; ++e) ss += y[e] * y[e];
                ss += __shfl_xor(ss, 1); ss += __shfl_xor(ss, 2); ss += __shfl_xor(ss, 4);
                const float rn = (1.0f / sqrtf(ss + 1e-6f)) * (mat == 0 ? 0.08838834764831845f : 1.0f);
#pragma unroll
                for (int e = 0; e < 16; ++e) y[e] *= rn;
                LAS unsigned char* dst = lds + (mat == 0 ? GL_QN : GL_KN) + i * GPITCH + sub * 32;
                u32x4 w0, w1; w0.x = cvt_pk_bf16(y[0], y[1]); w0.y = cvt_pk_bf16(y[2], y[3]); w0.z = cvt_pk_bf16(y[4], y[5]); w0.w = cvt_pk_bf16(y[6], y[7]);
                w1.x = cvt_pk_bf16(y[8], y[9]); w1.y = cvt_pk_bf16(y[10], y[11]); w1.z = cvt_pk_bf16(y[12], y[13]); w1.w = cvt_pk_bf16(y[14], y[15]);
                *(LAS u32x4*)dst = w0; *(LAS u32x4*)(dst + 16) = w1;
                if (mat == 1) { const float s = be * eg;
#pragma unroll
                    for (int e = 0; e < 16; e += 4) *(LAS f32x4*)(RHS + i * 256 + 128 + sub * 16 + e) = (f32x4){y[e] * s, y[e + 1] * s, y[e + 2] * s, y[e + 3] * s}; }
            } else {
#pragma unroll
                for (int e = 0; e < 16; e += 4) *(LAS f32x4*)(RHS + i * 256 + sub * 16 + e) = (f32x4){y[e] * be, y[e + 1] * be, y[e + 2] * be, y[e + 3] * be};
            }
        }
    }
    __syncthreads();
    {
        const int mat = wave >> 2, rbk = (wave >> 1) & 1, cbk = wave & 1;
        LAS const unsigned char* Ab = lds + GL_KN + (32 * rbk + r32) * GPITCH + hi * 16;
        LAS const unsigned char* Bb = lds + (mat == 0 ? GL_KN : GL_QN) + (32 * cbk + r32) * GPITCH + hi * 16;
        f32x16 acc;
#pragma unroll
        for (int r = 0; r < 16; ++r) acc[r] = 0.f;
#pragma unroll
        for (int d0 = 0; d0 < 8; ++d0) { const bf16x8 a = *(LAS const bf16x8*)(Ab + d0 * 32), b = *(LAS const bf16x8*)(Bb + d0 * 32); acc = MFMA32(a, b, acc); }
        const int cc = 32 * cbk + r32; const float gcc = GC[cc];
        if (mat == 0) {
#pragma unroll
            for (int r = 0; r < 16; ++r) { const int i = 32 * rbk + crow(r, hi); const float v = (i > cc) ? BETA[i] * acc[r] * __expf(GC[i] - gcc) : 0.f; MM[i * 68 + cc] = v; }
        } else {
            float v[16];
#pragma unroll
            for (int r = 0; r < 16; ++r) { const int j = 32 * rbk + crow(r, hi); v[r] = (cc >= j) ? acc[r] * __expf(gcc - GC[j]) : 0.f; }
            bf16x8* at = (bf16x8*)(rec + GU_AT);
            at[(cbk * 4 + 2 * rbk + 0) * 64 + lane] = pack8(v[0], v[1], v[2], v[3], v[4], v[5], v[6], v[7]);
            at[(cbk * 4 + 2 * rbk + 1) * 64 + lane] = pack8(v[8], v[9], v[10], v[11], v[12], v[13], v[14], v[15]);
        }
    }
    __syncthreads();
    float x[64];
#define FNMA(acc, a, b) asm("v_fma_f32 %0, -%1, %2, %0" : "+v"(acc) : "v"(a), "v"(b))
    if (tid < 256) {
        LAS const float* MMv = MM; asm volatile("" : "+v"(MMv));
        LAS const float* RHv = RHS + tid; asm volatile("" : "+v"(RHv));
#pragma unroll
        for (int i = 0; i < 64; ++i) {
            float a = RHv[i * 256];
#pragma unroll
            for (int m4 = 0; m4 < i; m4 += 4) { const f32x4 mm = *(LAS const f32x4*)(MMv + i * 68 + m4);
                FNMA(a, mm[0], x[m4]); if (m4 + 1 < i) FNMA(a, mm[1], x[m4 + 1]); if (m4 + 2 < i) FNMA(a, mm[2], x[m4 + 2]); if (m4 + 3 < i) FNMA(a, mm[3], x[m4 + 3]); }
            x[i] = a; asm volatile("" ::: "memory");
        }
    } else {
        const int w4 = wave - 4;
        if (w4 < 2) {
#pragma unroll
            for (int ff = 0; ff < 8; ++ff) { const int f = w4 * 8 + ff, ib = f >> 3, rb = (f >> 1) & 3, s = f & 1; const int i = 32 * ib + r32, dk0 = 32 * rb + 16 * s + 4 * hi;
                const u32x2 a = *(LAS const u32x2*)(lds + GL_QN + i * GPITCH + dk0 * 2), b = *(LAS const u32x2*)(lds + GL_QN + i * GPITCH + (dk0 + 8) * 2); const float e = EG[i];
                ((bf16x8*)(rec + GU_QG))[f * 64 + lane] = pack8(bf_lo(a.x) * e, bf_hi(a.x) * e, bf_lo(a.y) * e, bf_hi(a.y) * e, bf_lo(b.x) * e, bf_hi(b.x) * e, bf_lo(b.y) * e, bf_hi(b.y) * e); }
        } else {
#pragma unroll
            for (int ff = 0; ff < 8; ++ff) { const int f = (w4 - 2) * 8 + ff, rb = f >> 2, ib = (f >> 1) & 1, s = f & 1; const int i0 = 32 * ib + 16 * s + 4 * hi;
                LAS const unsigned char* kp = lds + GL_KN + (i0 + ((lane & 15) >> 2)) * GPITCH + (32 * rb + 16 * ((lane >> 4) & 1) + 4 * (lane & 3)) * 2;
                const s16x4 lo = lds_tr(kp), hh = lds_tr(kp + 8 * GPITCH);
                const f32x4 s0 = *(LAS const f32x4*)(DKS + i0), s1 = *(LAS const f32x4*)(DKS + i0 + 8);
#define BFV(x) __uint_as_float(((unsigned)(unsigned short)(x)) << 16)
                ((bf16x8*)(rec + GU_KD))[f * 64 + lane] = pack8(BFV(lo[0]) * s0[0], BFV(lo[1]) * s0[1], BFV(lo[2]) * s0[2], BFV(lo[3]) * s0[3], BFV(hh[0]) * s1[0], BFV(hh[1]) * s1[1], BFV(hh[2]) * s1[2], BFV(hh[3]) * s1[3]);
#undef BFV
            }
        }
    }
    __syncthreads();
    if (tid < 128) {
        unsigned* up = (unsigned*)(rec + GU_U); const int sl = tid >> 5, dvl = tid & 31;
#pragma unroll
        for (int ib = 0; ib < 2; ++ib)
#pragma unroll
            for (int p = 0; p < 8; ++p)
#pragma unroll
                for (int hh = 0; hh < 2; ++hh) { const int i = 32 * ib + (2 * p & 3) + 8 * (2 * p >> 2) + 4 * hh; up[((ib * 4 + sl) * 8 + p) * 64 + hh * 32 + dvl] = cvt_pk_bf16(x[i], x[i + 1]); }
    } else if (tid < 256) {
        LAS bf16_t* wl = (LAS bf16_t*)(lds + GL_QN);
#pragma unroll
        for (int i = 0; i < 64; ++i) wl[i * (GPITCH / 2) + (tid - 128)] = (bf16_t)(cvt_pk_bf16(x[i], 0.f) & 0xffffu);
    }
    __syncthreads();
#pragma unroll
    for (int ff = 0; ff < 2; ++ff) { const int f = wave * 2 + ff, ib = f >> 3, rb = (f >> 1) & 3, s = f & 1; const int i = 32 * ib + r32, dk0 = 32 * rb + 16 * s + 4 * hi;
        const u32x2 a = *(LAS const u32x2*)(lds + GL_QN + i * GPITCH + dk0 * 2), b = *(LAS const u32x2*)(lds + GL_QN + i * GPITCH + (dk0 + 8) * 2);
        ((u32x4*)(rec + GU_W))[f * 64 + lane] = (u32x4){a.x, a.y, b.x, b.y}; }
    __syncthreads();
}
__device__ __forceinline__ void ph_gdn_intra(const Args& A, LAS unsigned char* lds, int l) {
    for (int u = blockIdx.x; u < HB * NCH * 8 * 2; u += gridDim.x) { const int d = u & 1, h = (u >> 1) & 7, t = u >> 4, ch = t % NCH, bl = t / NCH; gdn_intra_unit(A, lds, l, bl, ch, h, d); }
}
constexpr int SC_SLOT = 57344, SC_OST = 2 * SC_SLOT;
__device__ __forceinline__ void gdn_scan_unit(const Args& A, LAS unsigned char* lds, int bl, int h, int d) {
    const int tid = tid_opaque(), lane = tid & 63, r32 = lane & 31, hi = lane >> 5, wave = __builtin_amdgcn_readfirstlane(tid >> 6);
#define SC_CH(step) (d ? ((step) < 4 ? 3 - (step) : NCH + 3 - (step)) : (step))
#define SC_UIDX(step) (((bl * NCH + SC_CH(step)) * 8 + h) * 2 + d)
    if (wave >= 4) {
        const int lw = wave - 4;
#define SC_ISSUE(step, slot) do { const unsigned char* rec_ = A.ws + WS_G + (size_t)SC_UIDX(step) * GU_BYTES + lane * 16; \
        _Pragma("unroll") for (int k_ = 0; k_ < 14; ++k_) __builtin_amdgcn_global_load_lds((const unsigned*)(rec_ + (lw * 14 + k_) * 1024), (LAS unsigned*)(lds + (slot) * SC_SLOT + (lw * 14 + k_) * 1024), 16, 0, 0); } while (0)
        SC_ISSUE(0, 0);
        asm volatile("s_waitcnt vmcnt(0)" ::: "memory"); __builtin_amdgcn_s_barrier();
        for (int step = 0; step < NCH; ++step) {
            if (step + 1 < NCH) SC_ISSUE(step + 1, (step + 1) & 1);
            asm volatile("s_waitcnt vmcnt(0)" ::: "memory"); __builtin_amdgcn_s_barrier();
        }
#undef SC_ISSUE
        return;
    }
    const int sl = wave;
    bf16_t* O = (bf16_t*)(A.ws + WS_H) + (size_t)d * HR * 1024;
    const float* GLv = (const float*)(A.ws + WS_GL);
    LAS unsigned char* ost = lds + SC_OST + sl * 4096;
    f32x16 S[4];
#pragma unroll
    for (int rb = 0; rb < 4; ++rb)
#pragma unroll
        for (int r = 0; r < 16; ++r) S[rb][r] = 0.f;
    unsigned un[16]; float gln;
    { const unsigned* Up = (const unsigned*)(A.ws + WS_G + (size_t)SC_UIDX(0) * GU_BYTES + GU_U) + lane;
#pragma unroll
      for (int q = 0; q < 16; ++q) un[q] = Up[(((q >> 3) * 4 + sl) * 8 + (q & 7)) * 64];
      gln = GLv[SC_UIDX(0)]; }
    __builtin_amdgcn_s_barrier();
    for (int step = 0; step < NCH; ++step) {
        const int ch = SC_CH(step);
        LAS const unsigned char* slot = lds + (step & 1) * SC_SLOT + lane * 16;
        unsigned uc[16]; const float gl = gln;
#pragma unroll
        for (int q = 0; q < 16; ++q) uc[q] = un[q];
        if (step + 1 < NCH) { const unsigned* Up = (const unsigned*)(A.ws + WS_G + (size_t)SC_UIDX(step + 1) * GU_BYTES + GU_U) + lane;
#pragma unroll
            for (int q = 0; q < 16; ++q) un[q] = Up[(((q >> 3) * 4 + sl) * 8 + (q & 7)) * 64];
            gln = GLv[SC_UIDX(step + 1)]; }
        f32x16 vn[2], o[2];
#pragma unroll
        for (int ib = 0; ib < 2; ++ib)
#pragma unroll
            for (int r = 0; r < 16; ++r) { vn[ib][r] = 0.f; o[ib][r] = 0.f; }
#pragma unroll
        for (int rb = 0; rb < 4; ++rb)
#pragma unroll
            for (int s = 0; s < 2; ++s) {
                const bf16x8 sb = pack8(S[rb][8 * s], S[rb][8 * s + 1], S[rb][8 * s + 2], S[rb][8 * s + 3], S[rb][8 * s + 4], S[rb][8 * s + 5], S[rb][8 * s + 6], S[rb][8 * s + 7]);
#pragma unroll
                for (int ib = 0; ib < 2; ++ib) { const int f = (ib * 4 + rb) * 2 + s;
                    vn[ib] = MFMA32(*(LAS const bf16x8*)(slot + GU_W + f * 1024), sb, vn[ib]); o[ib] = MFMA32(*(LAS const bf16x8*)(slot + GU_QG + f * 1024), sb, o[ib]); }
            }
#pragma unroll
        for (int ib = 0; ib < 2; ++ib)
#pragma unroll
            for (int p = 0; p < 8; ++p) { const unsigned w = uc[ib * 8 + p]; vn[ib][2 * p] = bf_lo(w) - vn[ib][2 * p]; vn[ib][2 * p + 1] = bf_hi(w) - vn[ib][2 * p + 1]; }
        bf16x8 vb[2][2];
#pragma unroll
        for (int ib = 0; ib < 2; ++ib) { vb[ib][0] = pack8(vn[ib][0], vn[ib][1], vn[ib][2], vn[ib][3], vn[ib][4], vn[ib][5], vn[ib][6], vn[ib][7]);
            vb[ib][1] = pack8(vn[ib][8], vn[ib][9], vn[ib][10], vn[ib][11], vn[ib][12], vn[ib][13], vn[ib][14], vn[ib][15]); }
#pragma unroll
        for (int ib = 0; ib < 2; ++ib)
#pragma unroll
            for (int jb = 0; jb < 2; ++jb)
#pragma unroll
                for (int s = 0; s < 2; ++s) o[ib] = MFMA32(*(LAS const bf16x8*)(slot + GU_AT + (ib * 4 + 2 * jb + s) * 1024), vb[jb][s], o[ib]);
#pragma unroll
        for (int rb = 0; rb < 4; ++rb) { S[rb] = S[rb] * gl;
#pragma unroll
            for (int ib = 0; ib < 2; ++ib)
#pragma unroll
                for (int s = 0; s < 2; ++s) S[rb] = MFMA32(*(LAS const bf16x8*)(slot + GU_KD + ((rb * 2 + ib) * 2 + s) * 1024), vb[ib][s], S[rb]); }
#pragma unroll
        for (int ib = 0; ib < 2; ++ib)
#pragma unroll
            for (int r = 0; r < 16; ++r) { const int i = 32 * ib + crow(r, hi); const int c = d ? 63 - i : i; *(LAS bf16_t*)(ost + c * 64 + r32 * 2) = (bf16_t)(cvt_pk_bf16(o[ib][r], 0.f) & 0xffffu); }
        asm volatile("s_waitcnt lgkmcnt(0)" ::: "memory");
        bf16_t* obase = O + ((size_t)bl * RB + ch * 64) * 1024 + h * 128 + 32 * sl;
#pragma unroll
        for (int k = 0; k < 4; ++k) { const int id = k * 64 + lane; const u32x4 v = *(LAS const u32x4*)(ost + id * 16); *(u32x4*)(obase + (size_t)(id >> 2) * 1024 + (id & 3) * 8) = v; }
        asm volatile("s_waitcnt lgkmcnt(0)" ::: "memory"); __builtin_amdgcn_s_barrier();
    }
#undef SC_CH
#undef SC_UIDX
}
__device__ __forceinline__ void ph_gdn_post(const Args& A, int l, bool dry) {
    const int tid = tid_opaque(), lane = tid & 63, gw = blockIdx.x * NWAVES + (tid >> 6), NGW = gridDim.x * NWAVES;
    const bf16_t* OF = (const bf16_t*)(A.ws + WS_H); const bf16_t* OB = OF + (size_t)HR * 1024; bf16_t* P = (bf16_t*)(A.ws + WS_P);
    const float* nw = A.in[I_DNNORM] + l * 128 + (lane & 7) * 16;
    for (int r = gw; r < HR; r += NGW) {
        const u32x4 f0 = *(const u32x4*)(OF + (size_t)r * 1024 + lane * 16), f1 = *(const u32x4*)(OF + (size_t)r * 1024 + lane * 16 + 8);
        const u32x4 b0 = *(const u32x4*)(OB + (size_t)r * 1024 + lane * 16), b1 = *(const u32x4*)(OB + (size_t)r * 1024 + lane * 16 + 8);
        bf16_t* zp = P + (size_t)r * LDP + C_Z + lane * 16;
        const u32x4 z0 = *(const u32x4*)zp, z1 = *(const u32x4*)(zp + 8);
        float o[16], z[16]; float ss = 0.f;
#pragma unroll
        for (int k = 0; k < 4; ++k) { o[2 * k] = bf_lo(f0[k]) + bf_lo(b0[k]); o[2 * k + 1] = bf_hi(f0[k]) + bf_hi(b0[k]); o[8 + 2 * k] = bf_lo(f1[k]) + bf_lo(b1[k]); o[8 + 2 * k + 1] = bf_hi(f1[k]) + bf_hi(b1[k]);
            z[2 * k] = bf_lo(z0[k]); z[2 * k + 1] = bf_hi(z0[k]); z[8 + 2 * k] = bf_lo(z1[k]); z[8 + 2 * k + 1] = bf_hi(z1[k]); }
#pragma unroll
        for (int e = 0; e < 16; ++e) ss += o[e] * o[e];
        ss += __shfl_xor(ss, 1); ss += __shfl_xor(ss, 2); ss += __shfl_xor(ss, 4);
        const float rn = 1.0f / sqrtf(ss * (1.0f / 128.0f) + 1e-6f);
#pragma unroll
        for (int e = 0; e < 16; ++e) o[e] = o[e] * rn * nw[e] * silu_f(z[e]);
        u32x4 w0, w1; w0.x = cvt_pk_bf16(o[0], o[1]); w0.y = cvt_pk_bf16(o[2], o[3]); w0.z = cvt_pk_bf16(o[4], o[5]); w0.w = cvt_pk_bf16(o[6], o[7]);
        w1.x = cvt_pk_bf16(o[8], o[9]); w1.y = cvt_pk_bf16(o[10], o[11]); w1.z = cvt_pk_bf16(o[12], o[13]); w1.w = cvt_pk_bf16(o[14], o[15]);
        bf16_t* zo = dry ? (bf16_t*)(A.ws + WS_TRASH) + tid * 16 : zp;
        *(u32x4*)zo = w0; *(u32x4*)(zo + 8) = w1;
    }
}
constexpr int NPH = 1 + 14 * 4;
__host__ __device__ inline bool phase_is_noop(int id) { if (id == 0) return false; const int it = (id - 1) / 14, k = (id - 1) % 14; return (k == 0 && it != 2) || k == 6; }
__global__ void __launch_bounds__(NTHR, 2) fwd(Args A) {
    extern __shared__ __attribute__((aligned(16))) unsigned char lds_raw[];
    LAS unsigned char* lds = (LAS unsigned char*)lds_raw;
    volatile LAS unsigned* MISC = (volatile LAS unsigned*)(lds + LDSCTL_OFF + 320);
    for (int u = threadIdx.x; u < (LDS_BYTES - LDSCTL_OFF) / 4; u += NTHR) ((LAS unsigned*)(lds + LDSCTL_OFF))[u] = 0u;
    __syncthreads();
    const int lo = A.ph_lo, hi = A.ph_hi, G = gridDim.x, bid = blockIdx.x;
    unsigned char* ws = A.ws;
    XcdBarrier bar; bar.bar = (unsigned*)(ws + WS_CTL) + CW_BAR; bar.x = 0; bar.st = nullptr;
    if (hi - lo > 1) bar = xcd_barrier_post((unsigned*)(ws + WS_CTL) + CW_BAR, MISC + 8);
#ifndef PHMASK
#define PHMASK 0x7fff
#endif
#ifndef DUP_MASK
#define DUP_MASK 0
#endif
#define RUNK(k, id, ...) do { if (((PHMASK >> (k)) & 1) && lo <= (id) && (id) < hi) { \
    if ((DUP_MASK >> (k)) & 1) { dry = true; __VA_ARGS__; xcd_barrier(bar); dry = false; } \
    __VA_ARGS__; if ((id) + 1 < hi) xcd_barrier(bar); } } while (0)
    bool dry = false;
    bf16_t* H = (bf16_t*)(ws + WS_H); bf16_t* P = (bf16_t*)(ws + WS_P);
    RUNK(14, 0, { ph_prologue(A, lds); __syncthreads(); ph_weights(A, lds, 0); });
    for (int it = 0; it < 4; ++it) {
        const int l = it >> 1, half = it & 1, base = 1 + 14 * it;
        if (it == 2) RUNK(0, base + 0, { ph_weights(A, lds, 1); });
        RUNK(1, base + 1, { ph_adaln(A, l, half); });
        RUNK(2, base + 2, {
            pg8::Gemm g{H, (const bf16_t*)(ws + WS_WIN), HR, NWIN, 2048, 2048}; pg8::StaticOrder S; S.init(HR, NWIN, G, bid);
            pg8::EpiInProj E{P, LDP, (float*)(ws + WS_AB), (const float*)(ws + WS_ROPEA), (const float*)(ws + WS_ROPED), A.in[I_ALOG] + l * 16, A.in[I_DTB] + l * 16, 0.08838834764831845f * LOG2E, 0.125f * LOG2E};
            pg8::gemm_phase<pg8::EpiInProj, pg8::StaticOrder, true, true>(lds, g, S, E); });
        RUNK(3, base + 3, { ph_gdn_intra(A, lds, l); });
        RUNK(4, base + 4, { if (bid < HB * 8 * 2) gdn_scan_unit(A, lds, bid >> 4, (bid >> 1) & 7, bid & 1); ph_attention(A, lds, l, half, it, dry); });
        RUNK(5, base + 5, { ph_gdn_post(A, l, dry); });
        RUNK(7, base + 7, {
            float* TOT = (float*)(ws + WS_TOT); bf16_t* Mo = (bf16_t*)(ws + WS_M);
            pg8::Gemm ga{P + C_QA, (const bf16_t*)(ws + WS_WPA), HR, 2048, 1024, LDP}; pg8::EpiMerge<0> Ea{P + C_G, LDP, TOT, Mo, 2048};
            pg8::Gemm gb{P + C_QD, (const bf16_t*)(ws + WS_WPB), HR, 2048, 1024, LDP}; pg8::EpiMerge<1> Eb{P + C_G + 2048, LDP, TOT, Mo, 2048};
            pg8::Gemm gc{P + C_Z, (const bf16_t*)(ws + WS_WPC), HR, 2048, 1024, LDP}; pg8::EpiMerge<2> Ec{P + C_G + 4096, LDP, TOT, Mo, 2048};
            if (l == 0) { pg8::StaticOrder S; S.init(HR, 2048, G, bid);
                pg8::gemm_phase<pg8::EpiMerge<0>, pg8::StaticOrder, true, true>(lds, ga, S, Ea); pg8::gemm_phase<pg8::EpiMerge<1>, pg8::StaticOrder, true, true>(lds, gb, S, Eb); pg8::gemm_phase<pg8::EpiMerge<2>, pg8::StaticOrder, true, true>(lds, gc, S, Ec); }
            else { pg8::LatentOrder S; S.init(2048, G, bid);
                pg8::gemm_phase<pg8::EpiMerge<0>, pg8::LatentOrder, true, true>(lds, ga, S, Ea); pg8::gemm_phase<pg8::EpiMerge<1>, pg8::LatentOrder, true, true>(lds, gb, S, Eb); pg8::gemm_phase<pg8::EpiMerge<2>, pg8::LatentOrder, true, true>(lds, gc, S, Ec); } });
        RUNK(8, base + 8, {
            pg8::Gemm g{(const bf16_t*)(ws + WS_M), (const bf16_t*)(ws + WS_WO), HR, 2048, 2048, 2048}; pg8::EpiF32 E{(float*)(ws + WS_OX), 2048};
            if (l == 0) { pg8::StaticOrder S; S.init(HR, 2048, G, bid); pg8::gemm_phase<pg8::EpiF32, pg8::StaticOrder, true, true>(lds, g, S, E); }
            else { pg8::LatentOrder S; S.init(2048, G, bid); pg8::gemm_phase<pg8::EpiF32, pg8::LatentOrder, true, true>(lds, g, S, E); } });
        RUNK(9, base + 9, { ph_resln<true>(A, l, half, (const float*)(ws + WS_OX), 2, A.in[I_LN1G] + l * DM, A.in[I_LN1B] + l * DM, dry); });
        RUNK(10, base + 10, {
            pg8::Gemm g{H, (const bf16_t*)(ws + WS_WUP), HR, NUP, 2048, 2048}; pg8::EpiBf16 E{(bf16_t*)(ws + WS_U), NUP};
            if (l == 0) { pg8::StaticOrder S; S.init(HR, NUP, G, bid); pg8::gemm_phase<pg8::EpiBf16, pg8::StaticOrder, true, true>(lds, g, S, E); }
            else { pg8::LatentOrder S; S.init(NUP, G, bid); pg8::gemm_phase<pg8::EpiBf16, pg8::LatentOrder, true, true>(lds, g, S, E); } });
        RUNK(11, base + 11, { ph_convact(A, l); });
        RUNK(12, base + 12, {
            pg8::Gemm g{(const bf16_t*)(ws + WS_ACT), (const bf16_t*)(ws + WS_WDN), HR, 2048, DFF, DFF}; pg8::EpiF32 E{(float*)(ws + WS_FX), 2048};
            if (l == 0) { pg8::StaticOrder S; S.init(HR, 2048, G, bid); pg8::gemm_phase<pg8::EpiF32, pg8::StaticOrder, true, true>(lds, g, S, E); }
            else { pg8::LatentOrder S; S.init(2048, G, bid); pg8::gemm_phase<pg8::EpiF32, pg8::LatentOrder, true, true>(lds, g, S, E); } });
        RUNK(13, base + 13, { ph_resln<false>(A, l, half, (const float*)(ws + WS_FX), 5, A.in[I_LN2G] + l * DM, A.in[I_LN2B] + l * DM, dry); });
    }
#undef RUNK
}

#ifndef MK_ONE_LAUNCH
#define MK_ONE_LAUNCH 1
#endif
extern "C" void kernel_launch(void* const* d_in, const int* in_sizes, int n_in, void* d_out, int out_size, void* d_ws, size_t ws_size, hipStream_t stream) {
    static int grid = 0;
    if (grid == 0) {
        if (n_in != 29 || out_size != NBATCH * SEQ * DM || ws_size < WS_END) { fprintf(stderr, "kernel_launch: unexpected problem (n_in %d, out %d, ws %zu < %zu)\n", n_in, out_size, ws_size, (size_t)WS_END); grid = -1; return; }
        int dev = 0, cus = 0, per_cu = 0;
        if (hipGetDevice(&dev) != hipSuccess || hipDeviceGetAttribute(&cus, hipDeviceAttributeMultiprocessorCount, dev) != hipSuccess) { grid = -1; return; }
        if (hipFuncSetAttribute((const void*)fwd, hipFuncAttributeMaxDynamicSharedMemorySize, LDS_BYTES) != hipSuccess) { fprintf(stderr, "kernel_launch: hipFuncSetAttribute failed\n"); grid = -1; return; }
        if (hipOccupancyMaxActiveBlocksPerMultiprocessor(&per_cu, (const void*)fwd, NTHR, LDS_BYTES) != hipSuccess || per_cu < 1) fprintf(stderr, "kernel_launch: occupancy query reports %d\n", per_cu);
        (void)hipGetLastError();
        grid = cus > 256 ? 256 : cus;
    }
    if (grid < 0) return;
    (void)hipMemsetAsync((char*)d_ws + WS_CTL, 0, CTL_ZERO_BYTES, stream);
    Args a{};
    for (int i = 0; i < 29; ++i) a.in[i] = (const float*)d_in[i];
    a.out = (float*)d_out; a.ws = (unsigned char*)d_ws;
#if MK_ONE_LAUNCH
    a.ph_lo = 0; a.ph_hi = NPH;
    hipLaunchKernelGGL(fwd, dim3(grid), dim3(NTHR), LDS_BYTES, stream, a);
#else
    for (int id = 0; id < NPH; ++id) { if (phase_is_noop(id)) continue; a.ph_lo = id; a.ph_hi = id + 1; hipLaunchKernelGGL(fwd, dim3(grid), dim3(NTHR), LDS_BYTES, stream, a); }
#endif
}
```

Baseline: 17.76 ms.

## Store GEMM intermediates in bf16, triple-buffer attention K/V, skip context rows in last-layer in-proj

The merge, output-projection and FFN-down GEMMs now write bf16 intermediates instead of fp32, and the residual-LN phases read bf16. This roughly halves that scratch traffic at some precision cost. Attention K/V staging moves from a double to a triple LDS ring, with split K-fragment loads and inline transpose reads, to deepen prefetch. A new in-projection order for the last layer computes only the context-row tiles the latent path needs. Several debug macros and opaque-value tweaks are also added.

```diff
diff --git a/kernel.hip b/kernel.hip
--- a/kernel.hip
+++ b/kernel.hip
@@ -29,6 +29,15 @@
     __device__ __forceinline__ void a_ready(const Unit&) const {}
     __device__ __forceinline__ void done(const Unit&) const {}
 };
+struct InProjLastOrder : StaticOrder {
+    __host__ __device__ void init(int N, int G_, int c_) { StaticOrder::init(64 * BM, N, G_, c_); }
+    __host__ __device__ bool next(int i, Unit& u) const {
+        const long L = (long)i * G + c;
+        if (L < nwg) { StaticOrder::next(i, u); u.pm += 1 + (u.pm >= 32 ? 1 : 0); return true; }
+        const int e = (int)(L - nwg); if (e >= 46) return false;
+        const int k = e % 23; u.pm = (e >= 23) ? 33 : 0; u.pn = (k < 2) ? 4 + k : (k < 22) ? 8 + k : 58; return true;
+    }
+};
 struct LatentOrder : StaticOrder {
     __host__ __device__ void init(int N, int G_, int c_) { StaticOrder::init(64 * BM, N, G_, c_); }
     __host__ __device__ bool next(int i, Unit& u) const { if (!StaticOrder::next(i, u)) return false; u.pm += 1 + (u.pm >= 32 ? 1 : 0); return true; }
@@ -72,7 +81,7 @@
 };
 template <int MODE> struct EpiMerge {
     static constexpr bool PERM = true, AFTER_DRAIN = false;
-    const bf16_t* G; int ldg; float* TOT; bf16_t* Mo; int ldc;
+    const bf16_t* G; int ldg; bf16_t* T1; bf16_t* T2; bf16_t* Mo; int ldc;
     __device__ __forceinline__ void operator()(const f32x4 (&acc)[2][2][4][2], const Unit& u, int wr, int wc, int fr, int fq) const {
         asm volatile("" : "+v"(fr), "+v"(fq));
         const int row0 = u.pm * BM + wr * 64 + fr, col0 = u.pn * BM + wc * 32 + 8 * fq;
@@ -85,17 +94,18 @@
                     const u32x4 gw = *(const u32x4*)(G + row * ldg + col);
                     f32x4 g0 = (f32x4){bf_lo(gw.x), bf_hi(gw.x), bf_lo(gw.y), bf_hi(gw.y)}, g1 = (f32x4){bf_lo(gw.z), bf_hi(gw.z), bf_lo(gw.w), bf_hi(gw.w)};
                     f32x4 v0 = acc[ai][bj][m][0] * g0, v1 = acc[ai][bj][m][1] * g1;
-                    float* tp = TOT + row * ldc + col;
-                    if (MODE >= 1) { v0 += *(const f32x4*)tp; v1 += *(const f32x4*)(tp + 4); }
-                    if (MODE <= 1) { *(f32x4*)tp = v0; *(f32x4*)(tp + 4) = v1; }
-                    else { u32x4 w; w.x = cvt_pk_bf16(v0[0], v0[1]); w.y = cvt_pk_bf16(v0[2], v0[3]); w.z = cvt_pk_bf16(v1[0], v1[1]); w.w = cvt_pk_bf16(v1[2], v1[3]);
-                        *(u32x4*)(Mo + row * ldc + col) = w; } }
+                    if (MODE == 2) { const u32x4 a = *(const u32x4*)(T1 + row * ldc + col), b = *(const u32x4*)(T2 + row * ldc + col);
+                        v0 += (f32x4){bf_lo(a.x) + bf_lo(b.x), bf_hi(a.x) + bf_hi(b.x), bf_lo(a.y) + bf_lo(b.y), bf_hi(a.y) + bf_hi(b.y)};
+                        v1 += (f32x4){bf_lo(a.z) + bf_lo(b.z), bf_hi(a.z) + bf_hi(b.z), bf_lo(a.w) + bf_lo(b.w), bf_hi(a.w) + bf_hi(b.w)}; }
+                    u32x4 w; w.x = cvt_pk_bf16(v0[0], v0[1]); w.y = cvt_pk_bf16(v0[2], v0[3]); w.z = cvt_pk_bf16(v1[0], v1[1]); w.w = cvt_pk_bf16(v1[2], v1[3]);
+                    bf16_t* dst = (MODE == 0) ? T1 : (MODE == 1) ? T2 : Mo;
+                    *(u32x4*)(dst + row * ldc + col) = w; }
                 asm volatile("" ::: "memory"); }
     }
 };
 struct EpiInProj {
     static constexpr bool PERM = true, AFTER_DRAIN = false;
-    bf16_t* P; int ldp; float* AB; const float* ropeA; const float* ropeD; const float* a_log; const float* dt_bias; float sA, sD;
+    bf16_t* P; int ldp; float* AB; const float* ropeA; const float* ropeD; const float* a_log; const float* dt_bias; float sA, sD; bool light;
     __device__ __forceinline__ void operator()(const f32x4 (&acc)[2][2][4][2], const Unit& u, int wr, int wc, int fr, int fq) const {
         asm volatile("" : "+v"(fr), "+v"(fq));
         const int pn = u.pn, tib = u.pm % 33; const bool is_ctx = (tib == 0);
@@ -103,6 +113,7 @@
         int type; float scale = 1.f;
         if (pn <= 3) { type = 1; scale = sA; } else if (pn == 4) type = 1; else if (pn == 5) type = 0; else if (pn <= 9) { type = 2; scale = sD; } else if (pn <= 13) type = 2;
         else if (pn <= 33) type = 0; else if (pn <= 57) type = 3; else type = 4;
+        if (light && type != 4) type = 0;
         if (type == 4) {
             if (wc == 0) {
                 const int c = 8 * fq;
@@ -287,7 +298,7 @@
 static_assert((size_t)HR * LDP * 2 <= 479 * MiB && (size_t)4224 * GU_BYTES <= 297 * MiB && (size_t)HR * NUP * 2 <= 479 * MiB && (size_t)HR * DFF * 2 <= 297 * MiB, "d_ws map");
 constexpr size_t WS_TRASH = 512 * 1024;
 constexpr int CW_BAR = 4096, CW_Q = 16384;
-constexpr int RING_BYTES = 131072, LDSCTL_OFF = RING_BYTES, LDS_BYTES = 147456;
+constexpr int RING_BYTES = 131072, LDS_BYTES = 147456, LDSCTL_OFF = LDS_BYTES - 1024;
 
 #define GAS __attribute__((address_space(1)))
 #define LAS __attribute__((address_space(3)))
@@ -306,6 +317,7 @@
     return v;
 }
 __device__ __forceinline__ int tid_opaque() { int t = threadIdx.x; asm volatile("" : "+v"(t)); return t; }
+__device__ __forceinline__ int opaque_s(int v) { asm volatile("" : "+s"(v)); return v; }
 __device__ __forceinline__ float silu_f(float x) { return x / (1.0f + __expf(-x)); }
 __device__ __forceinline__ int crow(int r, int hi) { return (r & 3) + 8 * (r >> 2) + 4 * hi; }
 __device__ __forceinline__ bf16x8 pack8(float a0, float a1, float a2, float a3, float a4, float a5, float a6, float a7) {
@@ -458,7 +470,7 @@
     }
 }
 __device__ __forceinline__ void row_src(const Args& A, int l, int half, int r, const float*& src, float*& dst, const float*& mod, bool& is_ctx) {
-    const int bl = r / RB, tp = r - bl * RB, b = half * HB + bl; is_ctx = tp < CTXL;
+    const int bl = r / RB, tp = r - bl * RB, b = opaque_s(half) * HB + bl; is_ctx = tp < CTXL;
     float* cx = (float*)(A.ws + WS_CX);
     dst = is_ctx ? cx + (size_t)(b * CTXL + tp) * DM : A.out + (size_t)(b * SEQ + tp - CTXL) * DM;
     if (l == 0) src = is_ctx ? A.in[I_CTX] + (size_t)(b * CTXL + tp) * DM : A.in[I_X] + (size_t)(b * SEQ + tp - CTXL) * DM; else src = dst;
@@ -490,7 +502,7 @@
         ada_store(v, mean, rstd, mod, mod + DM, H + (size_t)r * DM, lane);
     }
 }
-template <bool WITH_H> __device__ __forceinline__ void ph_resln(const Args& A, int l, int half, const float* Y, int gate_idx, const float* lng, const float* lnb, bool dry) {
+template <bool WITH_H> __device__ __forceinline__ void ph_resln(const Args& A, int l, int half, const bf16_t* Y, int gate_idx, const float* lng, const float* lnb, bool dry) {
     const int tid = tid_opaque(), lane = tid & 63, gw = blockIdx.x * NWAVES + (tid >> 6), NGW = gridDim.x * NWAVES;
     bf16_t* H = (bf16_t*)(A.ws + WS_H);
     for (int r = gw; r < HR; r += NGW) {
@@ -498,17 +510,19 @@
         if (is_ctx && l == 1) continue;
         if (!WITH_H) src = dst;
         if (dry) dst = (float*)(A.ws + WS_TRASH) + (tid >> 6) * DM;
-        const float* gate = mod + gate_idx * DM; const float* yrow = Y + (size_t)r * DM;
+        const float* gate = mod + gate_idx * DM; const bf16_t* yrow = Y + (size_t)r * DM;
         f32x4 v[8];
 #pragma unroll
-        for (int j = 0; j < 8; ++j) { const int e = 64 * j + lane; v[j] = *((const f32x4*)src + e) * DN_ALPHA + *((const f32x4*)gate + e) * *((const f32x4*)yrow + e); }
+        for (int j = 0; j < 8; ++j) { const int e = 64 * j + lane; const u32x2 yw = *((const u32x2*)yrow + e); const f32x4 yv = (f32x4){bf_lo(yw.x), bf_hi(yw.x), bf_lo(yw.y), bf_hi(yw.y)};
+            v[j] = *((const f32x4*)src + e) * DN_ALPHA + *((const f32x4*)gate + e) * yv; }
         float mean, rstd; ln_stats(v, mean, rstd);
 #pragma unroll
         for (int j = 0; j < 8; ++j) { const int e = 64 * j + lane; v[j] = (v[j] - mean) * rstd * *((const f32x4*)lng + e) + *((const f32x4*)lnb + e); *((f32x4*)dst + e) = v[j]; }
         if (WITH_H) { ln_stats(v, mean, rstd); ada_store(v, mean, rstd, mod + 3 * DM, mod + 4 * DM, dry ? (bf16_t*)(A.ws + WS_TRASH) + 131072 + (tid >> 6) * DM : H + (size_t)r * DM, lane); }
     }
 }
-__device__ __forceinline__ void ph_convact(const Args& A, int l) {
+__device__ __forceinline__ void ph_convact(const Args& A, int l_) {
+    const int l = opaque_s(l_);
     const int gt = blockIdx.x * NTHR + tid_opaque(), NT = gridDim.x * NTHR;
     const bf16_t* U = (const bf16_t*)(A.ws + WS_U); bf16_t* ACT = (bf16_t*)(A.ws + WS_ACT);
     const float* cw = A.in[I_FCW] + (size_t)l * 3 * NUP; const float* cb = A.in[I_FCB] + (size_t)l * NUP;
@@ -548,45 +562,55 @@
 __device__ __forceinline__ float max3f(float a, float b, float c) { float r; asm("v_max3_f32 %0, %1, %2, %3" : "=v"(r) : "v"(a), "v"(b), "v"(c)); return r; }
 __device__ __forceinline__ float xhalf_max(float m) { auto rr = __builtin_amdgcn_permlane32_swap(__float_as_uint(m), __float_as_uint(m), false, false); float r; asm("v_max_f32_e32 %0, %1, %2" : "=v"(r) : "v"(__uint_as_float(rr[0])), "v"(__uint_as_float(rr[1]))); return r; }
 __device__ __forceinline__ float xhalf_sum(float m) { auto rr = __builtin_amdgcn_permlane32_swap(__float_as_uint(m), __float_as_uint(m), false, false); return __uint_as_float(rr[0]) + __uint_as_float(rr[1]); }
+#ifndef ATT_EXP
+#define ATT_EXP 0
+#endif
 template <int DQK>
 __device__ __forceinline__ void attn_core(LAS unsigned char* lds, const bf16_t* Qrow, int kc0, const bf16_t* K0, const bf16_t* V0, int n0, const bf16_t* K1, const bf16_t* V1, int n1,
-                                          bool mask1, int qpos, int k1pos0, f32x16 (&oT)[4], float& mref, float& lsum) {
+                                          bool mask1, int qpos, int k1pos0, f32x16 (&oT)[4], float& mref, float& lsum, bool dryx = false) {
     const int tid = tid_opaque(), lane = tid & 63, r32 = lane & 31, hi = lane >> 5, wave = __builtin_amdgcn_readfirstlane(tid >> 6);
     bf16x8 qf[DQK / 16];
 #pragma unroll
     for (int d0 = 0; d0 < DQK / 16; ++d0) qf[d0] = *(const bf16x8*)(Qrow + d0 * 16 + hi * 8);
     const int c0 = 2 * wave, c1 = 2 * wave + 1;
-    const size_t kg0 = (size_t)(lane ^ c0) * LDP + c0 * 8, kg1 = (size_t)(lane ^ c1) * LDP + c1 * 8;
-    const size_t vg0 = (size_t)(16 * (c0 & 3) + (lane >> 2)) * LDP + (4 * (c0 >> 2) + (lane & 3)) * 8, vg1 = (size_t)(16 * (c1 & 3) + (lane >> 2)) * LDP + (4 * (c1 >> 2) + (lane & 3)) * 8;
-    const int vd0 = 32768 + ((c0 >> 2) * 8 + 2 * (c0 & 3)) * 512, vd1 = 32768 + ((c1 >> 2) * 8 + 2 * (c1 & 3)) * 512;
-#define AT_DMA_K(t, b) do { const bf16_t* kp_ = ((t) < n0) ? K0 + (size_t)(t) * 64 * LDP : K1 + (size_t)((t) - n0) * 64 * LDP; \
-        __builtin_amdgcn_global_load_lds((const unsigned*)(kp_ + kg0), (LAS unsigned*)(lds + (b) * 16384 + c0 * 1024), 16, 0, 0); \
-        __builtin_amdgcn_global_load_lds((const unsigned*)(kp_ + kg1), (LAS unsigned*)(lds + (b) * 16384 + c1 * 1024), 16, 0, 0); } while (0)
-#define AT_DMA_V(t, b) do { const bf16_t* vp_ = ((t) < n0) ? V0 + (size_t)(t) * 64 * LDP : V1 + (size_t)((t) - n0) * 64 * LDP; \
-        __builtin_amdgcn_global_load_lds((const unsigned*)(vp_ + vg0), (LAS unsigned*)(lds + (b) * 16384 + vd0), 16, 0, 0); \
-        __builtin_amdgcn_global_load_lds((const unsigned*)(vp_ + vg1), (LAS unsigned*)(lds + (b) * 16384 + vd1), 16, 0, 0); } while (0)
+    const unsigned kg0 = (unsigned)((lane ^ c0) * LDP + c0 * 8), kg1 = (unsigned)((lane ^ c1) * LDP + c1 * 8);
+    const unsigned vg0 = (unsigned)((16 * (c0 & 3) + (lane >> 2)) * LDP + (4 * (c0 >> 2) + (lane & 3)) * 8), vg1 = (unsigned)((16 * (c1 & 3) + (lane >> 2)) * LDP + (4 * (c1 >> 2) + (lane & 3)) * 8);
+    const int vd0 = 49152 + ((c0 >> 2) * 8 + 2 * (c0 & 3)) * 512, vd1 = 49152 + ((c1 >> 2) * 8 + 2 * (c1 & 3)) * 512;
+#define AT_DMA_K(t, s) do { const bf16_t* kp_ = ((t) < n0) ? K0 + (size_t)(t) * 64 * LDP : K1 + (size_t)((t) - n0) * 64 * LDP; \
+        __builtin_amdgcn_global_load_lds((const unsigned*)(kp_ + kg0), (LAS unsigned*)(lds + (s) * 16384 + c0 * 1024), 16, 0, 0); \
+        __builtin_amdgcn_global_load_lds((const unsigned*)(kp_ + kg1), (LAS unsigned*)(lds + (s) * 16384 + c1 * 1024), 16, 0, 0); } while (0)
+#define AT_DMA_V(t, s) do { const bf16_t* vp_ = ((t) < n0) ? V0 + (size_t)(t) * 64 * LDP : V1 + (size_t)((t) - n0) * 64 * LDP; \
+        __builtin_amdgcn_global_load_lds((const unsigned*)(vp_ + vg0), (LAS unsigned*)(lds + (s) * 16384 + vd0), 16, 0, 0); \
+        __builtin_amdgcn_global_load_lds((const unsigned*)(vp_ + vg1), (LAS unsigned*)(lds + (s) * 16384 + vd1), 16, 0, 0); } while (0)
     const int nt = n0 + n1;
-    const int vbase = 32768 + (4 * hi + ((lane & 15) >> 2)) * 64 + ((lane >> 4) & 1) * 32 + (lane & 3) * 8;
-#define AT_KLD(kb) do { kbo = (kb); if (DQK == 64) { _Pragma("unroll") for (int d0 = 0; d0 < 4; ++d0) { const int c_ = (kc0 >> 3) + 2 * d0 + hi; const int off_ = kbo + c_ * 1024 + ((r32 ^ c_) << 4); \
+    const int vbase = 49152 + (4 * hi + ((lane & 15) >> 2)) * 64 + ((lane >> 4) & 1) * 32 + (lane & 3) * 8;
+#define AT_KLD(kb) do { kbo = (kb); if (DQK == 64) { _Pragma("unroll") for (int d0 = 0; d0 < 2; ++d0) { const int c_ = (kc0 >> 3) + 2 * d0 + hi; const int off_ = kbo + c_ * 1024 + ((r32 ^ c_) << 4); \
             kf[2 * d0] = *(LAS const bf16x8*)(lds + off_); kf[2 * d0 + 1] = *(LAS const bf16x8*)(lds + off_ + 512); } } } while (0)
 #define AT_QK(P0, P1) do { _Pragma("unroll") for (int r_ = 0; r_ < 16; ++r_) { P0[r_] = 0.f; P1[r_] = 0.f; } \
-        if (DQK == 64) { _Pragma("unroll") for (int d0 = 0; d0 < 4; ++d0) { P0 = MFMA32(kf[2 * d0], qf[d0], P0); P1 = MFMA32(kf[2 * d0 + 1], qf[d0], P1); } } \
+        if (DQK == 64) { bf16x8 kg[4]; _Pragma("unroll") for (int d0 = 2; d0 < 4; ++d0) { const int c_ = (kc0 >> 3) + 2 * d0 + hi; const int off_ = kbo + c_ * 1024 + ((r32 ^ c_) << 4); \
+                kg[2 * d0 - 4] = *(LAS const bf16x8*)(lds + off_); kg[2 * d0 - 3] = *(LAS const bf16x8*)(lds + off_ + 512); } \
+            _Pragma("unroll") for (int d0 = 0; d0 < 2; ++d0) { P0 = MFMA32(kf[2 * d0], qf[d0], P0); P1 = MFMA32(kf[2 * d0 + 1], qf[d0], P1); } \
+            _Pragma("unroll") for (int d0 = 2; d0 < 4; ++d0) { P0 = MFMA32(kg[2 * d0 - 4], qf[d0], P0); P1 = MFMA32(kg[2 * d0 - 3], qf[d0], P1); } } \
         else { _Pragma("unroll") for (int d0 = 0; d0 < DQK / 16; ++d0) { const int c_ = (kc0 >> 3) + 2 * d0 + hi; const int off_ = kbo + c_ * 1024 + ((r32 ^ c_) << 4); \
             const bf16x8 a0_ = *(LAS const bf16x8*)(lds + off_), a1_ = *(LAS const bf16x8*)(lds + off_ + 512); P0 = MFMA32(a0_, qf[d0], P0); P1 = MFMA32(a1_, qf[d0], P1); } } } while (0)
-    bf16x8 kf[8]; int kbo = 0;
+    bf16x8 kf[4]; int kbo = 0;
     f32x16 pc0, pc1;
-    AT_DMA_K(0, 0); AT_DMA_V(0, 0); if (nt > 1) AT_DMA_K(1, 1);
+    AT_DMA_K(0, 0); AT_DMA_V(0, 0); if (nt > 1) { AT_DMA_K(1, 1); AT_DMA_V(1, 1); } if (nt > 2) AT_DMA_K(2, 2);
     asm volatile("s_waitcnt vmcnt(0)" ::: "memory"); __syncthreads();
     AT_KLD(0); AT_QK(pc0, pc1);
     __syncthreads();
+    int s0 = 0, s1 = 1, s2 = 2;
     for (int t = 0; t < nt; ++t) {
-        const int b = t & 1; const bool more1 = (t + 1 < nt), more2 = (t + 2 < nt);
-        if (more2) AT_DMA_K(t + 2, b);
-        if (more1) AT_DMA_V(t + 1, b ^ 1);
-        if (more1) { AT_KLD((b ^ 1) * 16384); }
+        const bool more1 = (t + 1 < nt), more2 = (t + 2 < nt), more3 = (t + 3 < nt);
+        if (!(ATT_EXP == 7 && dryx)) {
+        if (more3) AT_DMA_K(t + 3, s0);
+        if (more2) AT_DMA_V(t + 2, s2);
+        }
+        if (more1) { AT_KLD(s1 * 16384); }
         if (mask1 && t >= n0) { const int kb = k1pos0 + (t - n0) * 64 + 4 * hi - qpos;
 #pragma unroll
             for (int r = 0; r < 16; ++r) { const int dl = kb + (r & 3) + 8 * (r >> 2); if (dl > 128 || dl < -128) pc0[r] = -INFINITY; if (dl + 32 > 128 || dl + 32 < -128) pc1[r] = -INFINITY; } }
+        if (!(ATT_EXP == 1 && dryx)) {
         float tm = max3f(pc0[0], pc1[0], pc0[1]), tm2 = max3f(pc1[1], pc0[2], pc1[2]);
 #pragma unroll
         for (int r = 3; r < 15; r += 2) { tm = max3f(tm, pc0[r], pc1[r]); tm2 = max3f(tm2, pc0[r + 1], pc1[r + 1]); }
@@ -600,30 +624,41 @@
 #pragma unroll
         for (int r = 0; r < 16; ++r) { pc0[r] = __builtin_amdgcn_exp2f(pc0[r] - mref); pc1[r] = __builtin_amdgcn_exp2f(pc1[r] - mref); rs += pc0[r] + pc1[r]; }
         lsum += rs;
+        }
         bf16x8 pw[4];
         pw[0] = pack8(pc0[0], pc0[1], pc0[2], pc0[3], pc0[4], pc0[5], pc0[6], pc0[7]); pw[1] = pack8(pc0[8], pc0[9], pc0[10], pc0[11], pc0[12], pc0[13], pc0[14], pc0[15]);
         pw[2] = pack8(pc1[0], pc1[1], pc1[2], pc1[3], pc1[4], pc1[5], pc1[6], pc1[7]); pw[3] = pack8(pc1[8], pc1[9], pc1[10], pc1[11], pc1[12], pc1[13], pc1[14], pc1[15]);
-        LAS const unsigned char* vt = lds + b * 16384 + vbase;
+        const unsigned vt = (unsigned)(uintptr_t)(lds + s0 * 16384 + vbase);
         s16x4 va[4], vc[4];
-#define AT_VRD(dst, g) do { LAS const unsigned char* p_ = vt + (((g) >> 1) * 8 + 4 * ((g) & 1)) * 512; dst[0] = lds_tr(p_); dst[1] = lds_tr(p_ + 512); dst[2] = lds_tr(p_ + 1024); dst[3] = lds_tr(p_ + 1536); } while (0)
+#define AT_TR(dst, off) asm volatile("ds_read_b64_tr_b16 %0, %1 offset:%2" : "=&v"(dst) : "v"(vt), "n"(off) : "memory")
+#define AT_VRD(dst, g) do { AT_TR(dst[0], (((g) >> 1) * 8 + 4 * ((g) & 1)) * 512); AT_TR(dst[1], (((g) >> 1) * 8 + 4 * ((g) & 1)) * 512 + 512); \
+        AT_TR(dst[2], (((g) >> 1) * 8 + 4 * ((g) & 1)) * 512 + 1024); AT_TR(dst[3], (((g) >> 1) * 8 + 4 * ((g) & 1)) * 512 + 1536); } while (0)
+#define AT_LW(n) asm volatile("s_waitcnt lgkmcnt(" #n ")" ::: "memory")
 #define AT_PV(src, g) do { oT[(g) >> 1] = MFMA32(((bf16x8){src[0][0], src[0][1], src[0][2], src[0][3], src[1][0], src[1][1], src[1][2], src[1][3]}), pw[2 * ((g) & 1)], oT[(g) >> 1]); \
         oT[(g) >> 1] = MFMA32(((bf16x8){src[2][0], src[2][1], src[2][2], src[2][3], src[3][0], src[3][1], src[3][2], src[3][3]}), pw[2 * ((g) & 1) + 1], oT[(g) >> 1]); } while (0)
+        if (ATT_EXP == 2 && dryx) { if (more1) { AT_QK(pc0, pc1); } } else {
         AT_VRD(va, 0);
-        if (more1) { AT_QK(pc0, pc1); }
+        if (more1 && !(ATT_EXP == 3 && dryx)) { AT_QK(pc0, pc1); }
         __builtin_amdgcn_sched_barrier(0);
-        AT_VRD(vc, 1); __builtin_amdgcn_sched_barrier(0); AT_PV(va, 0); __builtin_amdgcn_sched_barrier(0);
-        AT_VRD(va, 2); __builtin_amdgcn_sched_barrier(0); AT_PV(vc, 1); __builtin_amdgcn_sched_barrier(0);
-        AT_VRD(vc, 3); __builtin_amdgcn_sched_barrier(0); AT_PV(va, 2); __builtin_amdgcn_sched_barrier(0);
-        AT_VRD(va, 4); __builtin_amdgcn_sched_barrier(0); AT_PV(vc, 3); __builtin_amdgcn_sched_barrier(0);
-        AT_VRD(vc, 5); __builtin_amdgcn_sched_barrier(0); AT_PV(va, 4); __builtin_amdgcn_sched_barrier(0);
-        AT_VRD(va, 6); __builtin_amdgcn_sched_barrier(0); AT_PV(vc, 5); __builtin_amdgcn_sched_barrier(0);
-        AT_VRD(vc, 7); __builtin_amdgcn_sched_barrier(0); AT_PV(va, 6); __builtin_amdgcn_sched_barrier(0);
+        AT_VRD(vc, 1); AT_LW(4); __builtin_amdgcn_sched_barrier(0); AT_PV(va, 0); __builtin_amdgcn_sched_barrier(0);
+        AT_VRD(va, 2); AT_LW(4); __builtin_amdgcn_sched_barrier(0); AT_PV(vc, 1); __builtin_amdgcn_sched_barrier(0);
+        AT_VRD(vc, 3); AT_LW(4); __builtin_amdgcn_sched_barrier(0); AT_PV(va, 2); __builtin_amdgcn_sched_barrier(0);
+        AT_VRD(va, 4); AT_LW(4); __builtin_amdgcn_sched_barrier(0); AT_PV(vc, 3); __builtin_amdgcn_sched_barrier(0);
+        AT_VRD(vc, 5); AT_LW(4); __builtin_amdgcn_sched_barrier(0); AT_PV(va, 4); __builtin_amdgcn_sched_barrier(0);
+        AT_VRD(va, 6); AT_LW(4); __builtin_amdgcn_sched_barrier(0); AT_PV(vc, 5); __builtin_amdgcn_sched_barrier(0);
+        AT_VRD(vc, 7); AT_LW(4); __builtin_amdgcn_sched_barrier(0); AT_PV(va, 6); __builtin_amdgcn_sched_barrier(0);
+        AT_LW(0); __builtin_amdgcn_sched_barrier(0);
         AT_PV(vc, 7);
+        }
 #undef AT_VRD
 #undef AT_PV
-        asm volatile("s_waitcnt vmcnt(0)" ::: "memory");
-        __syncthreads();
-    }
+#undef AT_TR
+#undef AT_LW
+        if (more3) { asm volatile("s_waitcnt vmcnt(4)" ::: "memory"); } else if (more2) { asm volatile("s_waitcnt vmcnt(2)" ::: "memory"); } else { asm volatile("s_waitcnt vmcnt(0)" ::: "memory"); }
+        asm volatile("s_waitcnt lgkmcnt(0)" ::: "memory"); if (!(ATT_EXP == 6 && dryx)) __builtin_amdgcn_s_barrier();
+        { const int tmp = s0; s0 = s1; s1 = s2; s2 = tmp; }
+    }
+    __syncthreads();
 #undef AT_DMA_K
 #undef AT_DMA_V
 #undef AT_QK
@@ -635,7 +670,8 @@
 #pragma unroll
         for (int g = 0; g < 4; ++g) { u32x2 w; w.x = cvt_pk_bf16(o[q][4 * g], o[q][4 * g + 1]); w.y = cvt_pk_bf16(o[q][4 * g + 2], o[q][4 * g + 3]); *(u32x2*)(orow + 32 * q + 8 * g + 4 * hi) = w; }
 }
-__device__ __forceinline__ void attnA_unit(const Args& A, LAS unsigned char* lds, int l, int bl, int nb, int pr, bool ctxq, bool dry) {
+__device__ __forceinline__ void attnA_unit(const Args& A, LAS unsigned char* lds, int l_, int bl, int nb, int pr, bool ctxq, bool dry) {
+    const int l = opaque_s(l_);
     const int tid = tid_opaque(), lane = tid & 63, r32 = lane & 31, hi = lane >> 5, wave = __builtin_amdgcn_readfirstlane(tid >> 6);
     bf16_t* P = (bf16_t*)(A.ws + WS_P);
     const int head = 2 * pr + (wave >> 2), kvh = pr >> 1, qloc = nb * 128 + 32 * (wave & 3) + r32;
@@ -650,7 +686,7 @@
 #pragma unroll
         for (int r = 0; r < 16; ++r) oT[q][r] = 0.f;
     float mref = -INFINITY, lsum = 0.f;
-    attn_core<128>(lds, P + qrow * LDP + C_QA + head * 128, 0, Kc, Vc, 4, Kc + (size_t)(CTXL + ks) * LDP, Vc + (size_t)(CTXL + ks) * LDP, n1, true, qloc, ks, oT, mref, lsum);
+    attn_core<128>(lds, P + qrow * LDP + C_QA + head * 128, 0, Kc, Vc, 4, Kc + (size_t)(CTXL + ks) * LDP, Vc + (size_t)(CTXL + ks) * LDP, n1, true, qloc, ks, oT, mref, lsum, dry);
     const float sk = A.in[I_SINK][l * 8 + head] * LOG2E;
     const float mf = fmaxf(mref, sk), sc = __builtin_amdgcn_exp2f(mref - mf);
     lsum = xhalf_sum(lsum);
@@ -659,7 +695,8 @@
     for (int q = 0; q < 4; ++q) oT[q] = oT[q] * f;
     attn_store(dry ? (bf16_t*)(A.ws + WS_TRASH) + tid * 128 : P + qrow * LDP + C_QA + head * 128, oT, hi);
 }
-__device__ __forceinline__ void attnB_unit(const Args& A, LAS unsigned char* lds, int l, int bl, int h, int qb, bool ctxq, bool dry) {
+__device__ __forceinline__ void attnB_unit(const Args& A, LAS unsigned char* lds, int l_, int bl, int h, int qb, bool ctxq, bool dry) {
+    const int l = opaque_s(l_);
     const int tid = tid_opaque(), lane = tid & 63, r32 = lane & 31, hi = lane >> 5, wave = __builtin_amdgcn_readfirstlane(tid >> 6);
     bf16_t* P = (bf16_t*)(A.ws + WS_P);
     const int sub = wave >> 2;
@@ -672,7 +709,7 @@
 #pragma unroll
         for (int r = 0; r < 16; ++r) oT[q][r] = 0.f;
     float mref = -INFINITY, lsum = 0.f;
-    attn_core<64>(lds, P + qrow * LDP + C_QD + h * 128 + sub * 64, sub * 64, Kc, Vc, ctxq ? 4 : NCH, Kc, Vc, 0, false, 0, 0, oT, mref, lsum);
+    attn_core<64>(lds, P + qrow * LDP + C_QD + h * 128 + sub * 64, sub * 64, Kc, Vc, ctxq ? 4 : NCH, Kc, Vc, 0, false, 0, 0, oT, mref, lsum, dry);
     lsum = xhalf_sum(lsum);
     const float inv = 1.0f / lsum;
     LAS float* xch = (LAS float*)lds + (wave & 3) * 4096;
@@ -703,49 +740,52 @@
 }
 __device__ __forceinline__ void ph_attention(const Args& A, LAS unsigned char* lds, int l, int half, int it, bool dry) {
     const int tid = tid_opaque();
-    unsigned* ctr = (unsigned*)(A.ws + WS_CTL) + CW_Q + 64 * (2 * it + (dry ? 1 : 0));
+    unsigned* ctr = (unsigned*)(A.ws + WS_CTL) + CW_Q + 64 * 8 * (2 * it + (dry ? 1 : 0));
     volatile LAS int* qw = (volatile LAS int*)(lds + LDSCTL_OFF + 64);
-    constexpr int NB_ = HB * 8 * 64, NA_ = HB * 64 * 4, NBC_ = HB * 8 * 2, NAC_ = HB * 2 * 4;
-    const int ntot = NB_ + NA_ + (l == 0 ? NBC_ + NAC_ : 0);
-    for (;;) {
-        if (tid == 0) *qw = (int)__hip_atomic_fetch_add(ctr, 1u, __ATOMIC_RELAXED, __HIP_MEMORY_SCOPE_AGENT);
-        __syncthreads();
-        int u = *qw;
-        __syncthreads();
-        if (u >= ntot) break;
-        if (u < NB_) { attnB_unit(A, lds, l, u >> 9, (u >> 6) & 7, u & 63, false, dry); continue; } u -= NB_;
-        if (u < NA_) { attnA_unit(A, lds, l, u >> 8, (u >> 2) & 63, u & 3, false, dry); continue; } u -= NA_;
-        if (u < NBC_) { attnB_unit(A, lds, l, u >> 4, (u >> 1) & 7, u & 1, true, dry); continue; } u -= NBC_;
-        attnA_unit(A, lds, l, u >> 3, (u >> 2) & 1, u & 3, true, dry);
-    }
-}
-constexpr int GL_QN = 0, GL_KN = 17408, GL_RHS = 34816, GL_MM = 100352, GL_GC = 117760, GL_BETA = 118016, GL_EG = 118272, GL_DK = 118528, GPITCH = 272;
-__device__ __forceinline__ void gdn_intra_unit(const Args& A, LAS unsigned char* lds, int l, int bl, int ch, int h, int d) {
-    const int tid_ = tid_opaque();
-    const int tid = tid_, lane = tid & 63, r32 = lane & 31, hi = lane >> 5, wave = __builtin_amdgcn_readfirstlane(tid >> 6);
+    const int nq = 128 + 64 + (l == 0 ? 6 : 0);
+    const int x0 = (int)(xb_xcc_id() & 7u);
+    for (int k = 0; k < 8; ++k) {
+        const int x = (x0 + k) & 7;
+        for (;;) {
+            if (tid == 0) *qw = (int)__hip_atomic_fetch_add(ctr + 64 * x, 1u, __ATOMIC_RELAXED, __HIP_MEMORY_SCOPE_AGENT);
+            __syncthreads();
+            int j = *qw;
+            __syncthreads();
+            if (j >= nq) break;
+            if (j < 128) { const int s = x + 8 * (j >> 6); attnB_unit(A, lds, l, s >> 3, s & 7, j & 63, false, dry); continue; } j -= 128;
+            if (j < 64) { const int u = x * 64 + j; attnA_unit(A, lds, l, u >> 8, (u >> 2) & 63, u & 3, false, dry); continue; } j -= 64;
+            if (j < 4) { const int u = x * 4 + j; attnB_unit(A, lds, l, u >> 4, (u >> 1) & 7, u & 1, true, dry); continue; } j -= 4;
+            { const int u = x * 2 + j; attnA_unit(A, lds, l, u >> 3, (u >> 2) & 1, u & 3, true, dry); }
+        }
+    }
+}
+constexpr int GL_QN = 0, GL_KN = 17408, GL_VK = 34816, GL_MM = 100352, GL_TB = 135168, GPITCH = 272;
+#define FNMA(acc, a, b) asm("v_fma_f32 %0, -%1, %2, %0" : "+v"(acc) : "v"(a), "v"(b))
+#define BFV(x) __uint_as_float(((unsigned)(unsigned short)(x)) << 16)
+__device__ __forceinline__ void gdn_intra_unit(const Args& A, LAS unsigned char* lds, int l_, int bl, int ch, int h) {
+    const int l = opaque_s(l_);
+    const int tid = tid_opaque(), lane = tid & 63, r32 = lane & 31, hi = lane >> 5, wave = __builtin_amdgcn_readfirstlane(tid >> 6);
     const bf16_t* P = (const bf16_t*)(A.ws + WS_P); const float* AB = (const float*)(A.ws + WS_AB);
-    const int uidx = ((bl * NCH + ch) * 8 + h) * 2 + d;
-    unsigned char* rec = A.ws + WS_G + (size_t)uidx * GU_BYTES;
+    const int uidx0 = ((bl * NCH + ch) * 8 + h) * 2;
     const size_t R0 = (size_t)bl * RB + ch * 64;
-    LAS float* GC = (LAS float*)(lds + GL_GC); LAS float* BETA = (LAS float*)(lds + GL_BETA); LAS float* EG = (LAS float*)(lds + GL_EG); LAS float* DKS = (LAS float*)(lds + GL_DK);
-    LAS float* RHS = (LAS float*)(lds + GL_RHS); LAS float* MM = (LAS float*)(lds + GL_MM);
-    if (wave == 0) {
+    LAS float* VK = (LAS float*)(lds + GL_VK);
+    if (wave < 2) {
+        const int d = wave; LAS float* TB = (LAS float*)(lds + GL_TB + d * 1024); LAS float* MMd = (LAS float*)(lds + GL_MM + d * 17408);
         const size_t row = R0 + (d ? 63 - lane : lane);
         float g = AB[row * 32 + d * 8 + h]; const float be = AB[row * 32 + 16 + d * 8 + h];
 #pragma unroll
         for (int o = 1; o < 64; o <<= 1) { const float t = __shfl_up(g, o); if (lane >= o) g += t; }
-        const float glast = __shfl(g, 63);
-        GC[lane] = g; BETA[lane] = be; EG[lane] = __expf(g); DKS[lane] = __expf(glast - g);
-        if (lane == 0) ((float*)(A.ws + WS_GL))[uidx] = __expf(glast);
-    }
-    __syncthreads();
+        const float glast = __shfl(g, 63); const float eg = __expf(g);
+        TB[lane] = g; TB[64 + lane] = be; TB[128 + lane] = eg; TB[192 + lane] = __expf(glast - g);
+        MMd[lane * 68 + 64] = be; MMd[lane * 68 + 65] = be * eg;
+        if (lane == 0) ((float*)(A.ws + WS_GL))[uidx0 + d] = __expf(glast);
+    }
     {
-        const int i = tid >> 3, sub = tid & 7, c = d ? 63 - i : i;
+        const int c = tid >> 3, sub = tid & 7;
         const int tp = ch * 64 + c;
         const bool has_prev = !(tp == 0 || tp == CTXL), has_next = !(tp == CTXL - 1 || tp == RB - 1);
         const bf16_t* xr = P + (R0 + c) * LDP + C_QKV + h * 128 + sub * 16;
         const float* cw = A.in[I_DNCONV] + (size_t)l * 3 * 3072 + h * 128 + sub * 16;
-        const float be = BETA[i], eg = EG[i];
 #pragma unroll
         for (int mat = 0; mat < 3; ++mat) {
             const bf16_t* xm = xr + mat * 1024; const float* wm = cw + mat * 1024;
@@ -770,24 +810,24 @@
                 const float rn = (1.0f / sqrtf(ss + 1e-6f)) * (mat == 0 ? 0.08838834764831845f : 1.0f);
 #pragma unroll
                 for (int e = 0; e < 16; ++e) y[e] *= rn;
-                LAS unsigned char* dst = lds + (mat == 0 ? GL_QN : GL_KN) + i * GPITCH + sub * 32;
+                LAS unsigned char* dst = lds + (mat == 0 ? GL_QN : GL_KN) + c * GPITCH + sub * 32;
                 u32x4 w0, w1; w0.x = cvt_pk_bf16(y[0], y[1]); w0.y = cvt_pk_bf16(y[2], y[3]); w0.z = cvt_pk_bf16(y[4], y[5]); w0.w = cvt_pk_bf16(y[6], y[7]);
                 w1.x = cvt_pk_bf16(y[8], y[9]); w1.y = cvt_pk_bf16(y[10], y[11]); w1.z = cvt_pk_bf16(y[12], y[13]); w1.w = cvt_pk_bf16(y[14], y[15]);
                 *(LAS u32x4*)dst = w0; *(LAS u32x4*)(dst + 16) = w1;
-                if (mat == 1) { const float s = be * eg;
-#pragma unroll
-                    for (int e = 0; e < 16; e += 4) *(LAS f32x4*)(RHS + i * 256 + 128 + sub * 16 + e) = (f32x4){y[e] * s, y[e + 1] * s, y[e + 2] * s, y[e + 3] * s}; }
-            } else {
-#pragma unroll
-                for (int e = 0; e < 16; e += 4) *(LAS f32x4*)(RHS + i * 256 + sub * 16 + e) = (f32x4){y[e] * be, y[e + 1] * be, y[e + 2] * be, y[e + 3] * be};
             }
-        }
-    }
-    __syncthreads();
-    {
+            if (mat >= 1) { LAS float* vk = VK + c * 256 + (mat == 1 ? 128 : 0) + sub * 16;
+#pragma unroll
+                for (int e = 0; e < 16; e += 4) *(LAS f32x4*)(vk + e) = (f32x4){y[e], y[e + 1], y[e + 2], y[e + 3]}; }
+        }
+    }
+    __syncthreads();
+#pragma unroll 1
+    for (int d = 0; d < 2; ++d) {
         const int mat = wave >> 2, rbk = (wave >> 1) & 1, cbk = wave & 1;
-        LAS const unsigned char* Ab = lds + GL_KN + (32 * rbk + r32) * GPITCH + hi * 16;
-        LAS const unsigned char* Bb = lds + (mat == 0 ? GL_KN : GL_QN) + (32 * cbk + r32) * GPITCH + hi * 16;
+        LAS const float* GC = (LAS const float*)(lds + GL_TB + d * 1024); LAS const float* BETA = GC + 64; LAS float* MM = (LAS float*)(lds + GL_MM + d * 17408);
+        const int ra = 32 * rbk + r32, rb_ = 32 * cbk + r32;
+        LAS const unsigned char* Ab = lds + GL_KN + (d ? 63 - ra : ra) * GPITCH + hi * 16;
+        LAS const unsigned char* Bb = lds + (mat == 0 ? GL_KN : GL_QN) + (d ? 63 - rb_ : rb_) * GPITCH + hi * 16;
         f32x16 acc;
 #pragma unroll
         for (int r = 0; r < 16; ++r) acc[r] = 0.f;
@@ -801,67 +841,78 @@
             float v[16];
 #pragma unroll
             for (int r = 0; r < 16; ++r) { const int j = 32 * rbk + crow(r, hi); v[r] = (cc >= j) ? acc[r] * __expf(gcc - GC[j]) : 0.f; }
-            bf16x8* at = (bf16x8*)(rec + GU_AT);
+            bf16x8* at = (bf16x8*)(A.ws + WS_G + (size_t)(uidx0 + d) * GU_BYTES + GU_AT);
             at[(cbk * 4 + 2 * rbk + 0) * 64 + lane] = pack8(v[0], v[1], v[2], v[3], v[4], v[5], v[6], v[7]);
             at[(cbk * 4 + 2 * rbk + 1) * 64 + lane] = pack8(v[8], v[9], v[10], v[11], v[12], v[13], v[14], v[15]);
         }
     }
-    __syncthreads();
-    float x[64];
-#define FNMA(acc, a, b) asm("v_fma_f32 %0, -%1, %2, %0" : "+v"(acc) : "v"(a), "v"(b))
-    if (tid < 256) {
-        LAS const float* MMv = MM; asm volatile("" : "+v"(MMv));
-        LAS const float* RHv = RHS + tid; asm volatile("" : "+v"(RHv));
-#pragma unroll
-        for (int i = 0; i < 64; ++i) {
-            float a = RHv[i * 256];
-#pragma unroll
-            for (int m4 = 0; m4 < i; m4 += 4) { const f32x4 mm = *(LAS const f32x4*)(MMv + i * 68 + m4);
-                FNMA(a, mm[0], x[m4]); if (m4 + 1 < i) FNMA(a, mm[1], x[m4 + 1]); if (m4 + 2 < i) FNMA(a, mm[2], x[m4 + 2]); if (m4 + 3 < i) FNMA(a, mm[3], x[m4 + 3]); }
-            x[i] = a; asm volatile("" ::: "memory");
-        }
-    } else {
-        const int w4 = wave - 4;
+    {
+        const int d = wave >> 2, w4 = wave & 3;
+        LAS const float* EG = (LAS const float*)(lds + GL_TB + d * 1024 + 512); LAS const float* DKS = EG + 64;
+        unsigned char* rec = A.ws + WS_G + (size_t)(uidx0 + d) * GU_BYTES;
         if (w4 < 2) {
 #pragma unroll
-            for (int ff = 0; ff < 8; ++ff) { const int f = w4 * 8 + ff, ib = f >> 3, rb = (f >> 1) & 3, s = f & 1; const int i = 32 * ib + r32, dk0 = 32 * rb + 16 * s + 4 * hi;
-                const u32x2 a = *(LAS const u32x2*)(lds + GL_QN + i * GPITCH + dk0 * 2), b = *(LAS const u32x2*)(lds + GL_QN + i * GPITCH + (dk0 + 8) * 2); const float e = EG[i];
+            for (int ff = 0; ff < 8; ++ff) { const int f = w4 * 8 + ff, ib = f >> 3, rb = (f >> 1) & 3, s = f & 1; const int i = 32 * ib + r32, dk0 = 32 * rb + 16 * s + 4 * hi; const int row = d ? 63 - i : i;
+                const u32x2 a = *(LAS const u32x2*)(lds + GL_QN + row * GPITCH + dk0 * 2), b = *(LAS const u32x2*)(lds + GL_QN + row * GPITCH + (dk0 + 8) * 2); const float e = EG[i];
                 ((bf16x8*)(rec + GU_QG))[f * 64 + lane] = pack8(bf_lo(a.x) * e, bf_hi(a.x) * e, bf_lo(a.y) * e, bf_hi(a.y) * e, bf_lo(b.x) * e, bf_hi(b.x) * e, bf_lo(b.y) * e, bf_hi(b.y) * e); }
         } else {
 #pragma unroll
-            for (int ff = 0; ff < 8; ++ff) { const int f = (w4 - 2) * 8 + ff, rb = f >> 2, ib = (f >> 1) & 1, s = f & 1; const int i0 = 32 * ib + 16 * s + 4 * hi;
-                LAS const unsigned char* kp = lds + GL_KN + (i0 + ((lane & 15) >> 2)) * GPITCH + (32 * rb + 16 * ((lane >> 4) & 1) + 4 * (lane & 3)) * 2;
-                const s16x4 lo = lds_tr(kp), hh = lds_tr(kp + 8 * GPITCH);
+            for (int ff = 0; ff < 8; ++ff) { const int f = (w4 - 2) * 8 + ff, rb = f >> 2, ib = (f >> 1) & 1, s = f & 1; const int i0 = 32 * ib + 16 * s + 4 * hi; const int ia = i0 + ((lane & 15) >> 2);
+                LAS const unsigned char* kp = lds + GL_KN + (d ? 63 - ia : ia) * GPITCH + (32 * rb + 16 * ((lane >> 4) & 1) + 4 * (lane & 3)) * 2;
+                const s16x4 lo = lds_tr(kp), hh = lds_tr(d ? kp - 8 * GPITCH : kp + 8 * GPITCH);
                 const f32x4 s0 = *(LAS const f32x4*)(DKS + i0), s1 = *(LAS const f32x4*)(DKS + i0 + 8);
-#define BFV(x) __uint_as_float(((unsigned)(unsigned short)(x)) << 16)
                 ((bf16x8*)(rec + GU_KD))[f * 64 + lane] = pack8(BFV(lo[0]) * s0[0], BFV(lo[1]) * s0[1], BFV(lo[2]) * s0[2], BFV(lo[3]) * s0[3], BFV(hh[0]) * s1[0], BFV(hh[1]) * s1[1], BFV(hh[2]) * s1[2], BFV(hh[3]) * s1[3]);
+            }
+        }
+    }
+    __syncthreads();
+    float x[64];
+    const int dD = opaque_s(wave >> 2), col = tid & 255;
+    {
+        LAS const float* MMv = (LAS const float*)(lds + GL_MM + dD * 17408); asm volatile("" : "+v"(MMv));
+        LAS const float* RHv = VK + col + (dD ? 63 * 256 : 0); asm volatile("" : "+v"(RHv));
+        const int colhalf = (col >> 7), strd = dD ? -256 : 256;
+#pragma unroll
+        for (int i = 0; i < 64; ++i) {
+            const f32x2 sc2 = *(LAS const f32x2*)(MMv + i * 68 + 64);
+            float a = RHv[i * strd] * (colhalf ? sc2.y : sc2.x), a1 = 0.f, a2 = 0.f, a3 = 0.f;
+#pragma unroll
+            for (int m4 = 0; m4 < i; m4 += 4) { const f32x4 mm = *(LAS const f32x4*)(MMv + i * 68 + m4);
+                FNMA(a, mm[0], x[m4]); if (m4 + 1 < i) FNMA(a1, mm[1], x[m4 + 1]); if (m4 + 2 < i) FNMA(a2, mm[2], x[m4 + 2]); if (m4 + 3 < i) FNMA(a3, mm[3], x[m4 + 3]); }
+            x[i] = (a + a1) + (a2 + a3); asm volatile("" ::: "memory");
+        }
+    }
+    __syncthreads();
+    {
+        unsigned char* rec = A.ws + WS_G + (size_t)(uidx0 + dD) * GU_BYTES;
+        if (col < 128) {
+            unsigned* up = (unsigned*)(rec + GU_U); const int sl = col >> 5, dvl = col & 31;
+#pragma unroll
+            for (int ib = 0; ib < 2; ++ib)
+#pragma unroll
+                for (int p = 0; p < 8; ++p)
+#pragma unroll
+                    for (int hh = 0; hh < 2; ++hh) { const int i = 32 * ib + (2 * p & 3) + 8 * (2 * p >> 2) + 4 * hh; up[((ib * 4 + sl) * 8 + p) * 64 + hh * 32 + dvl] = cvt_pk_bf16(x[i], x[i + 1]); }
+        } else {
+            LAS bf16_t* wl = (LAS bf16_t*)(lds + (dD ? GL_KN : GL_QN));
+#pragma unroll
+            for (int i = 0; i < 64; ++i) wl[i * (GPITCH / 2) + (col - 128)] = (bf16_t)(cvt_pk_bf16(x[i], 0.f) & 0xffffu);
+        }
+    }
+    __syncthreads();
+    {
+        unsigned char* rec = A.ws + WS_G + (size_t)(uidx0 + dD) * GU_BYTES; const int wl0 = dD ? GL_KN : GL_QN;
+#pragma unroll
+        for (int ff = 0; ff < 4; ++ff) { const int f = (wave & 3) * 4 + ff, ib = f >> 3, rb = (f >> 1) & 3, s = f & 1; const int i = 32 * ib + r32, dk0 = 32 * rb + 16 * s + 4 * hi;
+            const u32x2 a = *(LAS const u32x2*)(lds + wl0 + i * GPITCH + dk0 * 2), b = *(LAS const u32x2*)(lds + wl0 + i * GPITCH + (dk0 + 8) * 2);
+            ((u32x4*)(rec + GU_W))[f * 64 + lane] = (u32x4){a.x, a.y, b.x, b.y}; }
+    }
+    __syncthreads();
+}
+#undef FNMA
 #undef BFV
-            }
-        }
-    }
-    __syncthreads();
-    if (tid < 128) {
-        unsigned* up = (unsigned*)(rec + GU_U); const int sl = tid >> 5, dvl = tid & 31;
-#pragma unroll
-        for (int ib = 0; ib < 2; ++ib)
-#pragma unroll
-            for (int p = 0; p < 8; ++p)
-#pragma unroll
-                for (int hh = 0; hh < 2; ++hh) { const int i = 32 * ib + (2 * p & 3) + 8 * (2 * p >> 2) + 4 * hh; up[((ib * 4 + sl) * 8 + p) * 64 + hh * 32 + dvl] = cvt_pk_bf16(x[i], x[i + 1]); }
-    } else if (tid < 256) {
-        LAS bf16_t* wl = (LAS bf16_t*)(lds + GL_QN);
-#pragma unroll
-        for (int i = 0; i < 64; ++i) wl[i * (GPITCH / 2) + (tid - 128)] = (bf16_t)(cvt_pk_bf16(x[i], 0.f) & 0xffffu);
-    }
-    __syncthreads();
-#pragma unroll
-    for (int ff = 0; ff < 2; ++ff) { const int f = wave * 2 + ff, ib = f >> 3, rb = (f >> 1) & 3, s = f & 1; const int i = 32 * ib + r32, dk0 = 32 * rb + 16 * s + 4 * hi;
-        const u32x2 a = *(LAS const u32x2*)(lds + GL_QN + i * GPITCH + dk0 * 2), b = *(LAS const u32x2*)(lds + GL_QN + i * GPITCH + (dk0 + 8) * 2);
-        ((u32x4*)(rec + GU_W))[f * 64 + lane] = (u32x4){a.x, a.y, b.x, b.y}; }
-    __syncthreads();
-}
 __device__ __forceinline__ void ph_gdn_intra(const Args& A, LAS unsigned char* lds, int l) {
-    for (int u = blockIdx.x; u < HB * NCH * 8 * 2; u += gridDim.x) { const int d = u & 1, h = (u >> 1) & 7, t = u >> 4, ch = t % NCH, bl = t / NCH; gdn_intra_unit(A, lds, l, bl, ch, h, d); }
+    for (int u = blockIdx.x; u < HB * NCH * 8; u += gridDim.x) { const int h = u & 7, t = u >> 3, ch = t % NCH, bl = t / NCH; gdn_intra_unit(A, lds, l, bl, ch, h); }
 }
 constexpr int SC_SLOT = 57344, SC_OST = 2 * SC_SLOT;
 __device__ __forceinline__ void gdn_scan_unit(const Args& A, LAS unsigned char* lds, int bl, int h, int d) {
@@ -953,7 +1004,8 @@
 #undef SC_CH
 #undef SC_UIDX
 }
-__device__ __forceinline__ void ph_gdn_post(const Args& A, int l, bool dry) {
+__device__ __forceinline__ void ph_gdn_post(const Args& A, int l_, bool dry) {
+    const int l = opaque_s(l_);
     const int tid = tid_opaque(), lane = tid & 63, gw = blockIdx.x * NWAVES + (tid >> 6), NGW = gridDim.x * NWAVES;
     const bf16_t* OF = (const bf16_t*)(A.ws + WS_H); const bf16_t* OB = OF + (size_t)HR * 1024; bf16_t* P = (bf16_t*)(A.ws + WS_P);
     const float* nw = A.in[I_DNNORM] + l * 128 + (lane & 7) * 16;
@@ -980,63 +1032,69 @@
 }
 constexpr int NPH = 1 + 14 * 4;
 __host__ __device__ inline bool phase_is_noop(int id) { if (id == 0) return false; const int it = (id - 1) / 14, k = (id - 1) % 14; return (k == 0 && it != 2) || k == 6; }
-__global__ void __launch_bounds__(NTHR, 2) fwd(Args A) {
+__global__ void __launch_bounds__(NTHR, 2) fwd(Args A0) {
     extern __shared__ __attribute__((aligned(16))) unsigned char lds_raw[];
     LAS unsigned char* lds = (LAS unsigned char*)lds_raw;
     volatile LAS unsigned* MISC = (volatile LAS unsigned*)(lds + LDSCTL_OFF + 320);
     for (int u = threadIdx.x; u < (LDS_BYTES - LDSCTL_OFF) / 4; u += NTHR) ((LAS unsigned*)(lds + LDSCTL_OFF))[u] = 0u;
     __syncthreads();
-    const int lo = A.ph_lo, hi = A.ph_hi, G = gridDim.x, bid = blockIdx.x;
-    unsigned char* ws = A.ws;
-    XcdBarrier bar; bar.bar = (unsigned*)(ws + WS_CTL) + CW_BAR; bar.x = 0; bar.st = nullptr;
-    if (hi - lo > 1) bar = xcd_barrier_post((unsigned*)(ws + WS_CTL) + CW_BAR, MISC + 8);
+    const int lo = A0.ph_lo, hi = A0.ph_hi, G = gridDim.x, bid = blockIdx.x;
+    unsigned char* ws0 = A0.ws;
+    XcdBarrier bar; bar.bar = (unsigned*)(ws0 + WS_CTL) + CW_BAR; bar.x = 0; bar.st = nullptr;
+    if (hi - lo > 1) bar = xcd_barrier_post((unsigned*)(ws0 + WS_CTL) + CW_BAR, MISC + 8);
 #ifndef PHMASK
 #define PHMASK 0x7fff
 #endif
 #ifndef DUP_MASK
 #define DUP_MASK 0
 #endif
+#define EXTRA_BAR 0
+#define GA_ true
+#define GS_ true
 #define RUNK(k, id, ...) do { if (((PHMASK >> (k)) & 1) && lo <= (id) && (id) < hi) { \
+    KA_T ap_ = (KA_T)__builtin_amdgcn_kernarg_segment_ptr(); asm volatile("" : "+s"(ap_)); const Args& A = *(const Args*)ap_; unsigned char* ws = A.ws; \
+    bf16_t* H = (bf16_t*)(ws + WS_H); bf16_t* P = (bf16_t*)(ws + WS_P); (void)H; (void)P; \
     if ((DUP_MASK >> (k)) & 1) { dry = true; __VA_ARGS__; xcd_barrier(bar); dry = false; } \
-    __VA_ARGS__; if ((id) + 1 < hi) xcd_barrier(bar); } } while (0)
+    __VA_ARGS__; if ((id) + 1 < hi) { xcd_barrier(bar); if (EXTRA_BAR) { xcd_barrier(bar); xcd_barrier(bar); } } } } while (0)
+    typedef const __attribute__((address_space(4))) Args* KA_T;
     bool dry = false;
-    bf16_t* H = (bf16_t*)(ws + WS_H); bf16_t* P = (bf16_t*)(ws + WS_P);
     RUNK(14, 0, { ph_prologue(A, lds); __syncthreads(); ph_weights(A, lds, 0); });
     for (int it = 0; it < 4; ++it) {
         const int l = it >> 1, half = it & 1, base = 1 + 14 * it;
         if (it == 2) RUNK(0, base + 0, { ph_weights(A, lds, 1); });
         RUNK(1, base + 1, { ph_adaln(A, l, half); });
         RUNK(2, base + 2, {
-            pg8::Gemm g{H, (const bf16_t*)(ws + WS_WIN), HR, NWIN, 2048, 2048}; pg8::StaticOrder S; S.init(HR, NWIN, G, bid);
-            pg8::EpiInProj E{P, LDP, (float*)(ws + WS_AB), (const float*)(ws + WS_ROPEA), (const float*)(ws + WS_ROPED), A.in[I_ALOG] + l * 16, A.in[I_DTB] + l * 16, 0.08838834764831845f * LOG2E, 0.125f * LOG2E};
-            pg8::gemm_phase<pg8::EpiInProj, pg8::StaticOrder, true, true>(lds, g, S, E); });
+            pg8::Gemm g{H, (const bf16_t*)(ws + WS_WIN), HR, NWIN, 2048, 2048};
+            pg8::EpiInProj E{P, LDP, (float*)(ws + WS_AB), (const float*)(ws + WS_ROPEA), (const float*)(ws + WS_ROPED), A.in[I_ALOG] + l * 16, A.in[I_DTB] + l * 16, 0.08838834764831845f * LOG2E, 0.125f * LOG2E, dry};
+            if (l == 0) { pg8::StaticOrder S; S.init(HR, NWIN, G, bid); pg8::gemm_phase<pg8::EpiInProj, pg8::StaticOrder, GA_, GS_>(lds, g, S, E); }
+            else { pg8::InProjLastOrder S; S.init(NWIN, G, bid); pg8::gemm_phase<pg8::EpiInProj, pg8::InProjLastOrder, GA_, GS_>(lds, g, S, E); } });
         RUNK(3, base + 3, { ph_gdn_intra(A, lds, l); });
-        RUNK(4, base + 4, { if (bid < HB * 8 * 2) gdn_scan_unit(A, lds, bid >> 4, (bid >> 1) & 7, bid & 1); ph_attention(A, lds, l, half, it, dry); });
+        RUNK(4, base + 4, { if (bid < HB * 8 * 2 && !(dry && ATT_EXP >= 5)) gdn_scan_unit(A, lds, bid >> 4, (bid >> 1) & 7, bid & 1); if (!(dry && ATT_EXP == 4)) ph_attention(A, lds, l, half, it, dry); });
         RUNK(5, base + 5, { ph_gdn_post(A, l, dry); });
         RUNK(7, base + 7, {
-            float* TOT = (float*)(ws + WS_TOT); bf16_t* Mo = (bf16_t*)(ws + WS_M);
-            pg8::Gemm ga{P + C_QA, (const bf16_t*)(ws + WS_WPA), HR, 2048, 1024, LDP}; pg8::EpiMerge<0> Ea{P + C_G, LDP, TOT, Mo, 2048};
-            pg8::Gemm gb{P + C_QD, (const bf16_t*)(ws + WS_WPB), HR, 2048, 1024, LDP}; pg8::EpiMerge<1> Eb{P + C_G + 2048, LDP, TOT, Mo, 2048};
-            pg8::Gemm gc{P + C_Z, (const bf16_t*)(ws + WS_WPC), HR, 2048, 1024, LDP}; pg8::EpiMerge<2> Ec{P + C_G + 4096, LDP, TOT, Mo, 2048};
+            bf16_t* T1 = (bf16_t*)(ws + WS_TOT); bf16_t* T2 = T1 + (size_t)HR * 2048; bf16_t* Mo = (bf16_t*)(ws + WS_M);
+            pg8::Gemm ga{P + C_QA, (const bf16_t*)(ws + WS_WPA), HR, 2048, 1024, LDP}; pg8::EpiMerge<0> Ea{P + C_G, LDP, T1, T2, Mo, 2048};
+            pg8::Gemm gb{P + C_QD, (const bf16_t*)(ws + WS_WPB), HR, 2048, 1024, LDP}; pg8::EpiMerge<1> Eb{P + C_G + 2048, LDP, T1, T2, Mo, 2048};
+            pg8::Gemm gc{P + C_Z, (const bf16_t*)(ws + WS_WPC), HR, 2048, 1024, LDP}; pg8::EpiMerge<2> Ec{P + C_G + 4096, LDP, T1, T2, Mo, 2048};
             if (l == 0) { pg8::StaticOrder S; S.init(HR, 2048, G, bid);
-                pg8::gemm_phase<pg8::EpiMerge<0>, pg8::StaticOrder, true, true>(lds, ga, S, Ea); pg8::gemm_phase<pg8::EpiMerge<1>, pg8::StaticOrder, true, true>(lds, gb, S, Eb); pg8::gemm_phase<pg8::EpiMerge<2>, pg8::StaticOrder, true, true>(lds, gc, S, Ec); }
+                pg8::gemm_phase<pg8::EpiMerge<0>, pg8::StaticOrder, GA_, GS_>(lds, ga, S, Ea); pg8::gemm_phase<pg8::EpiMerge<1>, pg8::StaticOrder, GA_, GS_>(lds, gb, S, Eb); pg8::gemm_phase<pg8::EpiMerge<2>, pg8::StaticOrder, GA_, GS_>(lds, gc, S, Ec); }
             else { pg8::LatentOrder S; S.init(2048, G, bid);
-                pg8::gemm_phase<pg8::EpiMerge<0>, pg8::LatentOrder, true, true>(lds, ga, S, Ea); pg8::gemm_phase<pg8::EpiMerge<1>, pg8::LatentOrder, true, true>(lds, gb, S, Eb); pg8::gemm_phase<pg8::EpiMerge<2>, pg8::LatentOrder, true, true>(lds, gc, S, Ec); } });
+                pg8::gemm_phase<pg8::EpiMerge<0>, pg8::LatentOrder, GA_, GS_>(lds, ga, S, Ea); pg8::gemm_phase<pg8::EpiMerge<1>, pg8::LatentOrder, GA_, GS_>(lds, gb, S, Eb); pg8::gemm_phase<pg8::EpiMerge<2>, pg8::LatentOrder, GA_, GS_>(lds, gc, S, Ec); } });
         RUNK(8, base + 8, {
-            pg8::Gemm g{(const bf16_t*)(ws + WS_M), (const bf16_t*)(ws + WS_WO), HR, 2048, 2048, 2048}; pg8::EpiF32 E{(float*)(ws + WS_OX), 2048};
-            if (l == 0) { pg8::StaticOrder S; S.init(HR, 2048, G, bid); pg8::gemm_phase<pg8::EpiF32, pg8::StaticOrder, true, true>(lds, g, S, E); }
-            else { pg8::LatentOrder S; S.init(2048, G, bid); pg8::gemm_phase<pg8::EpiF32, pg8::LatentOrder, true, true>(lds, g, S, E); } });
-        RUNK(9, base + 9, { ph_resln<true>(A, l, half, (const float*)(ws + WS_OX), 2, A.in[I_LN1G] + l * DM, A.in[I_LN1B] + l * DM, dry); });
+            pg8::Gemm g{(const bf16_t*)(ws + WS_M), (const bf16_t*)(ws + WS_WO), HR, 2048, 2048, 2048}; pg8::EpiBf16 E{(bf16_t*)(ws + WS_OX), 2048};
+            if (l == 0) { pg8::StaticOrder S; S.init(HR, 2048, G, bid); pg8::gemm_phase<pg8::EpiBf16, pg8::StaticOrder, GA_, GS_>(lds, g, S, E); }
+            else { pg8::LatentOrder S; S.init(2048, G, bid); pg8::gemm_phase<pg8::EpiBf16, pg8::LatentOrder, GA_, GS_>(lds, g, S, E); } });
+        RUNK(9, base + 9, { ph_resln<true>(A, l, half, (const bf16_t*)(ws + WS_OX), 2, A.in[I_LN1G] + l * DM, A.in[I_LN1B] + l * DM, dry); });
         RUNK(10, base + 10, {
             pg8::Gemm g{H, (const bf16_t*)(ws + WS_WUP), HR, NUP, 2048, 2048}; pg8::EpiBf16 E{(bf16_t*)(ws + WS_U), NUP};
-            if (l == 0) { pg8::StaticOrder S; S.init(HR, NUP, G, bid); pg8::gemm_phase<pg8::EpiBf16, pg8::StaticOrder, true, true>(lds, g, S, E); }
-            else { pg8::LatentOrder S; S.init(NUP, G, bid); pg8::gemm_phase<pg8::EpiBf16, pg8::LatentOrder, true, true>(lds, g, S, E); } });
+            if (l == 0) { pg8::StaticOrder S; S.init(HR, NUP, G, bid); pg8::gemm_phase<pg8::EpiBf16, pg8::StaticOrder, GA_, GS_>(lds, g, S, E); }
+            else { pg8::LatentOrder S; S.init(NUP, G, bid); pg8::gemm_phase<pg8::EpiBf16, pg8::LatentOrder, GA_, GS_>(lds, g, S, E); } });
         RUNK(11, base + 11, { ph_convact(A, l); });
         RUNK(12, base + 12, {
-            pg8::Gemm g{(const bf16_t*)(ws + WS_ACT), (const bf16_t*)(ws + WS_WDN), HR, 2048, DFF, DFF}; pg8::EpiF32 E{(float*)(ws + WS_FX), 2048};
-            if (l == 0) { pg8::StaticOrder S; S.init(HR, 2048, G, bid); pg8::gemm_phase<pg8::EpiF32, pg8::StaticOrder, true, true>(lds, g, S, E); }
-            else { pg8::LatentOrder S; S.init(2048, G, bid); pg8::gemm_phase<pg8::EpiF32, pg8::LatentOrder, true, true>(lds, g, S, E); } });
-        RUNK(13, base + 13, { ph_resln<false>(A, l, half, (const float*)(ws + WS_FX), 5, A.in[I_LN2G] + l * DM, A.in[I_LN2B] + l * DM, dry); });
+            pg8::Gemm g{(const bf16_t*)(ws + WS_ACT), (const bf16_t*)(ws + WS_WDN), HR, 2048, DFF, DFF}; pg8::EpiBf16 E{(bf16_t*)(ws + WS_FX), 2048};
+            if (l == 0) { pg8::StaticOrder S; S.init(HR, 2048, G, bid); pg8::gemm_phase<pg8::EpiBf16, pg8::StaticOrder, GA_, GS_>(lds, g, S, E); }
+            else { pg8::LatentOrder S; S.init(2048, G, bid); pg8::gemm_phase<pg8::EpiBf16, pg8::LatentOrder, GA_, GS_>(lds, g, S, E); } });
+        RUNK(13, base + 13, { ph_resln<false>(A, l, half, (const bf16_t*)(ws + WS_FX), 5, A.in[I_LN2G] + l * DM, A.in[I_LN2B] + l * DM, dry); });
     }
 #undef RUNK
 }
```

Measured after the change: 17.26 ms. -2.8%, faster.
